# Performance work log

Hardware: AMD Instinct MI355X
Metric: run time of the kernel (lower is better)

## Reference

```python
"""Hybrid decoder trunk: DEPTH post-norm (DeepNorm) layers, each = [parallel gated token-mixer sublayer] + [SwiGLU sublayer].

Token-mixer sublayer (Griffin/Hawk-style parallel merge):
  one combined input projection x @ w_in -> [q,k,v of 8 stick-breaking heads | q,k,v of 8 MoBA heads | gate_sb | gate_moba]
  branch A: causal stick-breaking attention (no softmax, no positional encoding, strictly causal)
  branch B: MoBA block-sparse softmax attention with partial rotary (first quarter of each head dim, theta=5e5)
  each branch -> D_MODEL via its own branch projection; merged = sigmoid(g_sb)*A + sigmoid(g_moba)*B; one output projection.
Post-norm residual: x <- LayerNorm(alpha*x + sublayer(x)), alpha=(2*DEPTH)^(1/4).

Inputs: x (BATCH, SEQ, D_MODEL) float32; per-layer parameters stacked on a leading DEPTH axis.
Output: (BATCH, SEQ, D_MODEL).
"""
import jax, jax.numpy as jnp
from jax import lax
import numpy as np

D_MODEL = 1024
BATCH = 2
SEQ = 8192
DEPTH = 2

HEAD_DIM = 64
SB_HEADS = 8
MOBA_HEADS = 8
SB_WIDTH = SB_HEADS * HEAD_DIM
MOBA_WIDTH = MOBA_HEADS * HEAD_DIM
SB_Q_BLOCK = 128
MOBA_BLOCK = 256
MOBA_TOPK = 3
MOBA_Q_CHUNK = 128
ROPE_THETA = 500000.0
ROPE_DIM = HEAD_DIM // 4
D_FF = -(-8 * D_MODEL // (3 * 256)) * 256
DEEPNORM_ALPHA = (2 * DEPTH) ** 0.25
DEEPNORM_BETA = (8 * DEPTH) ** -0.25
LN_EPS = 1e-5
IN_COLS = 3 * SB_WIDTH + 3 * MOBA_WIDTH + 2 * D_MODEL


def layer_norm(x, g, b):
    xf = x.astype(jnp.float32)
    mu = jnp.mean(xf, axis=-1, keepdims=True)
    var = jnp.mean(jnp.square(xf - mu), axis=-1, keepdims=True)
    y = (xf - mu) * lax.rsqrt(var + LN_EPS) * g.astype(jnp.float32) + b.astype(jnp.float32)
    return y.astype(x.dtype)


def partial_rope(x, pos):
    half = ROPE_DIM // 2
    inv_freq = ROPE_THETA ** (-jnp.arange(0, ROPE_DIM, 2, dtype=jnp.float32) / ROPE_DIM)
    ang = pos.astype(jnp.float32)[:, None] * inv_freq[None, :]
    cos, sin = jnp.cos(ang), jnp.sin(ang)
    xf = x.astype(jnp.float32)
    x1, x2, rest = xf[..., :half], xf[..., half:ROPE_DIM], xf[..., ROPE_DIM:]
    out = jnp.concatenate([x1 * cos - x2 * sin, x2 * cos + x1 * sin, rest], axis=-1)
    return out.astype(x.dtype)


def stick_breaking_attention(q, k, v):
    B, H, S, dh = q.shape
    nblk = S // SB_Q_BLOCK
    scale = dh ** -0.5
    kpos = jnp.arange(S)
    qb = q.reshape(B, H, nblk, SB_Q_BLOCK, dh).transpose(2, 0, 1, 3, 4)

    def block(args):
        qi, i = args
        qpos = i * SB_Q_BLOCK + jnp.arange(SB_Q_BLOCK)
        z = jnp.einsum('bhqd,bhkd->bhqk', qi, k).astype(jnp.float32) * scale
        past = kpos[None, :] < qpos[:, None]
        log_keep = jnp.where(past, jax.nn.log_sigmoid(-z), 0.0)
        suffix = lax.cumsum(log_keep, axis=3, reverse=True) - log_keep
        w = jnp.where(past, jnp.exp(jax.nn.log_sigmoid(z) + suffix), 0.0)
        return jnp.einsum('bhqk,bhkd->bhqd', w.astype(v.dtype), v)

    out = lax.map(block, (qb, jnp.arange(nblk)))
    return out.transpose(1, 2, 0, 3, 4).reshape(B, H, S, dh)


def moba_attention(q, k, v):
    B, H, S, dh = q.shape
    nb = -(-S // MOBA_BLOCK)
    pad = nb * MOBA_BLOCK - S
    kp = jnp.pad(k, ((0, 0), (0, 0), (0, pad), (0, 0)))
    vp = jnp.pad(v, ((0, 0), (0, 0), (0, pad), (0, 0)))
    kb = kp.reshape(B, H, nb, MOBA_BLOCK, dh)
    vb = vp.reshape(B, H, nb, MOBA_BLOCK, dh)
    kmean = jnp.mean(kb.astype(jnp.float32), axis=3).astype(k.dtype)
    topk = min(MOBA_TOPK, nb)
    nchunk = S // MOBA_Q_CHUNK
    qc = q.reshape(B, H, nchunk, MOBA_Q_CHUNK, dh).transpose(2, 0, 1, 3, 4)
    bi = jnp.arange(B)[:, None, None, None]
    hi = jnp.arange(H)[None, :, None, None]
    blk_ids = jnp.arange(nb)
    scale = dh ** -0.5

    def chunk(args):
        qi, c = args
        qpos = c * MOBA_Q_CHUNK + jnp.arange(MOBA_Q_CHUNK)
        own = (c * MOBA_Q_CHUNK) // MOBA_BLOCK
        gate = jnp.einsum('bhqd,bhnd->bhqn', qi, kmean).astype(jnp.float32)
        gate = jnp.where(blk_ids < own, gate, -jnp.inf)
        _, idx = lax.top_k(gate, topk)
        valid = idx < own
        k_sel = kb[bi, hi, idx]
        v_sel = vb[bi, hi, idx]
        s_sel = jnp.einsum('bhqd,bhqnkd->bhqnk', qi, k_sel).astype(jnp.float32) * scale
        s_sel = jnp.where(valid[..., None], s_sel, -jnp.inf).reshape(B, H, MOBA_Q_CHUNK, topk * MOBA_BLOCK)
        k_own = lax.dynamic_slice_in_dim(kb, own, 1, axis=2)[:, :, 0]
        v_own = lax.dynamic_slice_in_dim(vb, own, 1, axis=2)[:, :, 0]
        s_own = jnp.einsum('bhqd,bhkd->bhqk', qi, k_own).astype(jnp.float32) * scale
        own_pos = own * MOBA_BLOCK + jnp.arange(MOBA_BLOCK)
        s_own = jnp.where(own_pos[None, :] <= qpos[:, None], s_own, -jnp.inf)
        p = jax.nn.softmax(jnp.concatenate([s_sel, s_own], axis=-1), axis=-1).astype(v.dtype)
        p_sel = p[..., :topk * MOBA_BLOCK].reshape(B, H, MOBA_Q_CHUNK, topk, MOBA_BLOCK)
        p_own = p[..., topk * MOBA_BLOCK:]
        return (jnp.einsum('bhqnk,bhqnkd->bhqd', p_sel, v_sel)
                + jnp.einsum('bhqk,bhkd->bhqd', p_own, v_own))

    out = lax.map(chunk, (qc, jnp.arange(nchunk)))
    return out.transpose(1, 2, 0, 3, 4).reshape(B, H, S, dh)


def heads(t, n_heads):
    B, S, _ = t.shape
    return t.reshape(B, S, n_heads, HEAD_DIM).transpose(0, 2, 1, 3)


def merge_heads(t):
    B, H, S, dh = t.shape
    return t.transpose(0, 2, 1, 3).reshape(B, S, H * dh)


def hybrid_mixer(x, w_in, w_branch_sb, w_branch_moba, w_out):
    S = x.shape[1]
    proj = x @ w_in
    cuts = np.cumsum([SB_WIDTH, SB_WIDTH, SB_WIDTH, MOBA_WIDTH, MOBA_WIDTH, MOBA_WIDTH, D_MODEL]).tolist()
    q_sb, k_sb, v_sb, q_mb, k_mb, v_mb, g_sb, g_mb = jnp.split(proj, cuts, axis=-1)
    pos = jnp.arange(S)
    o_sb = stick_breaking_attention(heads(q_sb, SB_HEADS), heads(k_sb, SB_HEADS), heads(v_sb, SB_HEADS))
    o_mb = moba_attention(partial_rope(heads(q_mb, MOBA_HEADS), pos),
                          partial_rope(heads(k_mb, MOBA_HEADS), pos),
                          heads(v_mb, MOBA_HEADS))
    branch_sb = merge_heads(o_sb) @ w_branch_sb
    branch_mb = merge_heads(o_mb) @ w_branch_moba
    merged = jax.nn.sigmoid(g_sb) * branch_sb + jax.nn.sigmoid(g_mb) * branch_mb
    return merged @ w_out


def swiglu(x, w_gate, w_up, w_down):
    return (jax.nn.silu(x @ w_gate) * (x @ w_up)) @ w_down


def setup_inputs(seed: int = 0) -> dict:
    key = jax.random.key(seed)
    ks = jax.random.split(key, 12)
    nrm = lambda k, shape, s: jax.random.normal(k, shape, jnp.float32) * s
    L = DEPTH
    return {
        "x": jax.random.normal(ks[0], (BATCH, SEQ, D_MODEL), jnp.float32),
        "w_in": nrm(ks[1], (L, D_MODEL, IN_COLS), D_MODEL ** -0.5),
        "w_branch_sb": nrm(ks[2], (L, SB_WIDTH, D_MODEL), SB_WIDTH ** -0.5),
        "w_branch_moba": nrm(ks[3], (L, MOBA_WIDTH, D_MODEL), MOBA_WIDTH ** -0.5),
        "w_out": nrm(ks[4], (L, D_MODEL, D_MODEL), D_MODEL ** -0.5 * DEEPNORM_BETA),
        "ln_mix_g": 1.0 + nrm(ks[5], (L, D_MODEL), 0.02),
        "ln_mix_b": nrm(ks[6], (L, D_MODEL), 0.02),
        "w_ffn_gate": nrm(ks[7], (L, D_MODEL, D_FF), D_MODEL ** -0.5),
        "w_ffn_up": nrm(ks[8], (L, D_MODEL, D_FF), D_MODEL ** -0.5),
        "w_ffn_down": nrm(ks[9], (L, D_FF, D_MODEL), D_FF ** -0.5 * DEEPNORM_BETA),
        "ln_ffn_g": 1.0 + nrm(ks[10], (L, D_MODEL), 0.02),
        "ln_ffn_b": nrm(ks[11], (L, D_MODEL), 0.02),
    }


def reference(x, w_in, w_branch_sb, w_branch_moba, w_out, ln_mix_g, ln_mix_b,
              w_ffn_gate, w_ffn_up, w_ffn_down, ln_ffn_g, ln_ffn_b):
    for l in range(DEPTH):
        mix = hybrid_mixer(x, w_in[l], w_branch_sb[l], w_branch_moba[l], w_out[l])
        x = layer_norm(DEEPNORM_ALPHA * x + mix, ln_mix_g[l], ln_mix_b[l])
        ffn = swiglu(x, w_ffn_gate[l], w_ffn_up[l], w_ffn_down[l])
        x = layer_norm(DEEPNORM_ALPHA * x + ffn, ln_ffn_g[l], ln_ffn_b[l])
    return x
```

## Files before the change

### kernel.hip

```cpp
#include <hip/hip_runtime.h>
#include <hip/hip_cooperative_groups.h>
#include <cstdio>
#include <cstdint>
namespace cg = cooperative_groups;

namespace pg8 {
#define PG8_LAS __attribute__((address_space(3)))
typedef unsigned short bf16_t;
typedef short bf16x8 __attribute__((ext_vector_type(8)));
typedef float f32x4 __attribute__((ext_vector_type(4)));
typedef float f32x2 __attribute__((ext_vector_type(2)));
typedef unsigned u32x4 __attribute__((ext_vector_type(4)));
constexpr int BM = 256, BK = 64, HALF = 128, HTB = HALF * BK * 2, STAGE_BYTES = 8 * HTB, NXCD = 8, WGM = 8;

__host__ __device__ __forceinline__ int lds_byte(int r, int c) { const int st = (r >> 4) * 2 + (c >> 5), rr = r & 15, cc = c & 31, ob = rr * 64 + cc * 2; return st * 1024 + (ob ^ (((ob >> 9) & 1) << 5)); }
__host__ __device__ __forceinline__ void stage_rc(int b, int& R, int& C) { const int st = b / 1024, sb = b % 1024, swz = sb ^ (((sb >> 9) & 1) << 5); R = (st >> 1) * 16 + swz / 64; C = (st & 1) * 32 + (swz % 64) / 2; }
__host__ __device__ __forceinline__ int perm32(int rho) { const int n = rho >> 4, i = rho & 15; return 8 * (i >> 2) + 4 * n + (i & 3); }

struct Unit { int pm, pn; };
struct Gemm { const bf16_t* A; const bf16_t* Bt; int M, N, K; };

struct StaticOrder {
    int nM, nN, nwg, G, c;
    __host__ __device__ void init(int M, int N, int G_, int c_) { nM = M / BM; nN = N / BM; nwg = nM * nN; G = G_; c = c_; }
    __host__ __device__ bool next(int i, Unit& u) const {
        const long L = (long)i * G + c; if (L >= nwg) return false;
        int wgid = (int)L; { const int q = nwg / NXCD, r = nwg % NXCD, xcd = wgid % NXCD, off = wgid / NXCD; wgid = (xcd < r ? xcd * (q + 1) : r * (q + 1) + (xcd - r) * q) + off; }
        const int nig = WGM * nN, gid = wgid / nig, fm = gid * WGM, gsz = (nM - fm) < WGM ? (nM - fm) : WGM;
        u.pm = fm + ((wgid % nig) % gsz); u.pn = (wgid % nig) / gsz; return true;
    }
};

__device__ __forceinline__ unsigned cvt_pk_bf16(float lo, float hi) { unsigned r; asm volatile("v_cvt_pk_bf16_f32 %0, %1, %2" : "=v"(r) : "v"(lo), "v"(hi)); return r; }
__device__ __forceinline__ float bf_lo(unsigned w) { return __uint_as_float(w << 16); }
__device__ __forceinline__ float bf_hi(unsigned w) { return __uint_as_float(w & 0xffff0000u); }
__device__ __forceinline__ float sigmoidf_(float x) { return 1.0f / (1.0f + __expf(-x)); }

typedef f32x4 Acc[2][2][4][2];

struct EpiBf16 {
    static constexpr bool PERM = true, MID = false;
    bf16_t* O; int ldc;
    __device__ __forceinline__ void mid(Acc&, const Unit&, int, int, int, int) const {}
    __device__ __forceinline__ void operator()(Acc& acc, const Unit& u, int wr, int wc, int fr, int fq) const {
        const int row0 = u.pm * BM + wr * 64 + fr, col0 = u.pn * BM + wc * 32 + 8 * fq;
#pragma unroll
        for (int ai = 0; ai < 2; ++ai)
#pragma unroll
            for (int m = 0; m < 4; ++m) { bf16_t* rowp = O + (size_t)(row0 + ai * HALF + m * 16) * ldc + col0;
#pragma unroll
                for (int bj = 0; bj < 2; ++bj) { const f32x4 v0 = acc[ai][bj][m][0], v1 = acc[ai][bj][m][1];
                    u32x4 w; w.x = cvt_pk_bf16(v0[0], v0[1]); w.y = cvt_pk_bf16(v0[2], v0[3]); w.z = cvt_pk_bf16(v1[0], v1[1]); w.w = cvt_pk_bf16(v1[2], v1[3]);
                    *(u32x4*)(rowp + bj * HALF) = w; } }
    }
};

struct EpiInProj {
    static constexpr bool PERM = true, MID = false;
    bf16_t* QK; bf16_t* G; const float* rope; float* kpart;
    __device__ __forceinline__ void mid(Acc&, const Unit&, int, int, int, int) const {}
    __device__ __forceinline__ void operator()(Acc& acc, const Unit& u, int wr, int wc, int fr, int fq) const {
        const int pn = u.pn, seg = pn >> 1;
        const int row0 = u.pm * BM + wr * 64 + fr;
        bf16_t* base = pn < 8 ? QK : G; const int colt = (pn < 8 ? pn : pn - 8) * BM;
        const int col0 = colt + wc * 32 + 8 * fq;
        const float sc = (pn < 8 && (seg == 0 || seg == 2)) ? 0.125f : 1.0f;
        const bool do_rope = pn >= 4 && pn < 8 && (wc & 1) == 0;
        const bool do_sum = pn >= 6 && pn < 8;
        f32x4 cs_[2][2];
#pragma unroll
        for (int bj = 0; bj < 2; ++bj)
#pragma unroll
            for (int n = 0; n < 2; ++n) cs_[bj][n] = (f32x4){0.f, 0.f, 0.f, 0.f};
#pragma unroll
        for (int ai = 0; ai < 2; ++ai)
#pragma unroll
            for (int m = 0; m < 4; ++m) { const int row = row0 + ai * HALF + m * 16;
                if (do_rope) { const f32x4* cs = (const f32x4*)(rope + (size_t)(row & 8191) * 16);
                    const f32x4 c0 = cs[0], c1 = cs[1], c2 = cs[2], c3 = cs[3];
                    const f32x4 cosA = {c0[0], c0[2], c1[0], c1[2]}, cosB = {c2[0], c2[2], c3[0], c3[2]}, sinA = {c0[1], c0[3], c1[1], c1[3]}, sinB = {c2[1], c2[3], c3[1], c3[3]};
#pragma unroll
                    for (int bj = 0; bj < 2; ++bj)
#pragma unroll
                        for (int n = 0; n < 2; ++n) { const f32x4 v = acc[ai][bj][m][n]; f32x4 p;
#pragma unroll
                            for (int i = 0; i < 4; ++i) p[i] = __shfl_xor(v[i], 16);
                            const f32x4 c = n == 0 ? cosA : cosB, sn = n == 0 ? sinA : sinB;
                            const f32x4 r = fq == 0 ? v * c - p * sn : v * c + p * sn;
                            if (fq < 2) acc[ai][bj][m][n] = r; } }
                bf16_t* rowp = base + (size_t)row * 2048 + col0;
#pragma unroll
                for (int bj = 0; bj < 2; ++bj) { cs_[bj][0] += acc[ai][bj][m][0]; cs_[bj][1] += acc[ai][bj][m][1];
                    const f32x4 v0 = acc[ai][bj][m][0] * sc, v1 = acc[ai][bj][m][1] * sc;
                    u32x4 w; w.x = cvt_pk_bf16(v0[0], v0[1]); w.y = cvt_pk_bf16(v0[2], v0[3]); w.z = cvt_pk_bf16(v1[0], v1[1]); w.w = cvt_pk_bf16(v1[2], v1[3]);
                    *(u32x4*)(rowp + bj * HALF) = w; }
                asm volatile("" ::: "memory"); }
        if (do_sum) {
#pragma unroll
            for (int bj = 0; bj < 2; ++bj)
#pragma unroll
                for (int n = 0; n < 2; ++n) { f32x4 s = cs_[bj][n];
#pragma unroll
                    for (int i = 0; i < 4; ++i) { float t = s[i]; t += __shfl_xor(t, 1); t += __shfl_xor(t, 2); t += __shfl_xor(t, 4); t += __shfl_xor(t, 8); s[i] = t; }
                    if (fr == 0) *(f32x4*)(kpart + ((size_t)u.pm * 2 + wr) * 512 + (pn - 6) * BM + bj * HALF + wc * 32 + 8 * fq + 4 * n) = s; }
        }
    }
};

struct EpiMerged {
    static constexpr bool PERM = true, MID = true;
    const bf16_t* G; bf16_t* O;
    __device__ __forceinline__ void mid(Acc& acc, const Unit& u, int wr, int wc, int fr_, int fq) const {
        int fr = fr_; asm volatile("" : "+v"(fr));
        const int row0 = u.pm * BM + wr * 64 + fr, col0 = u.pn * BM + wc * 32 + 8 * fq;
#pragma unroll
        for (int ai = 0; ai < 2; ++ai)
#pragma unroll
            for (int m = 0; m < 4; ++m) { const bf16_t* gp = G + (size_t)(row0 + ai * HALF + m * 16) * 2048 + col0;
#pragma unroll
                for (int bj = 0; bj < 2; ++bj) { const u32x4 a = *(const u32x4*)(gp + bj * HALF), b = *(const u32x4*)(gp + 1024 + bj * HALF);
#pragma unroll
                    for (int j = 0; j < 4; ++j) { const float a0 = bf_lo(a[j]), a1 = bf_hi(a[j]), b0 = fmaxf(bf_lo(b[j]), -60.f), b1 = fmaxf(bf_hi(b[j]), -60.f);
                        const float r0 = sigmoidf_(a0) * (1.0f + __expf(-b0)), r1 = sigmoidf_(a1) * (1.0f + __expf(-b1));
                        acc[ai][bj][m][j >> 1][(j & 1) * 2] *= r0; acc[ai][bj][m][j >> 1][(j & 1) * 2 + 1] *= r1; } }
                asm volatile("" ::: "memory"); }
    }
    __device__ __forceinline__ void operator()(Acc& acc, const Unit& u, int wr, int wc, int fr, int fq) const {
        const int row0 = u.pm * BM + wr * 64 + fr, col0 = u.pn * BM + wc * 32 + 8 * fq;
#pragma unroll
        for (int ai = 0; ai < 2; ++ai)
#pragma unroll
            for (int m = 0; m < 4; ++m) { const size_t r = (size_t)(row0 + ai * HALF + m * 16);
#pragma unroll
                for (int bj = 0; bj < 2; ++bj) { const u32x4 b = *(const u32x4*)(G + r * 2048 + 1024 + col0 + bj * HALF);
                    float o[8];
#pragma unroll
                    for (int j = 0; j < 4; ++j) { const float b0 = fmaxf(bf_lo(b[j]), -60.f), b1 = fmaxf(bf_hi(b[j]), -60.f);
                        o[2 * j] = acc[ai][bj][m][j >> 1][(j & 1) * 2] * sigmoidf_(b0); o[2 * j + 1] = acc[ai][bj][m][j >> 1][(j & 1) * 2 + 1] * sigmoidf_(b1); }
                    u32x4 w; w.x = cvt_pk_bf16(o[0], o[1]); w.y = cvt_pk_bf16(o[2], o[3]); w.z = cvt_pk_bf16(o[4], o[5]); w.w = cvt_pk_bf16(o[6], o[7]);
                    *(u32x4*)(O + r * 1024 + col0 + bj * HALF) = w; }
                asm volatile("" ::: "memory"); }
    }
};

struct EpiResid {
    static constexpr bool PERM = false, MID = false;
    const float* X; float* Y; float alpha;
    __device__ __forceinline__ void mid(Acc&, const Unit&, int, int, int, int) const {}
    __device__ __forceinline__ void operator()(Acc& acc, const Unit& u, int wr, int wc, int fr, int fq) const {
        const int row0 = u.pm * BM + wr * 64 + fr, col0 = u.pn * BM + wc * 32 + 4 * fq;
#pragma unroll
        for (int ai = 0; ai < 2; ++ai)
#pragma unroll
            for (int m = 0; m < 4; ++m) { const size_t off = (size_t)(row0 + ai * HALF + m * 16) * 1024 + col0;
#pragma unroll
                for (int bj = 0; bj < 2; ++bj)
#pragma unroll
                    for (int n = 0; n < 2; ++n) { const f32x4 x = *(const f32x4*)(X + off + bj * HALF + n * 16);
                        *(f32x4*)(Y + off + bj * HALF + n * 16) = x * alpha + acc[ai][bj][m][n]; } }
    }
};

struct EpiSwiglu {
    static constexpr bool PERM = true, MID = false;
    bf16_t* H;
    __device__ __forceinline__ void mid(Acc&, const Unit&, int, int, int, int) const {}
    __device__ __forceinline__ void operator()(Acc& acc, const Unit& u, int wr, int wc, int fr, int fq) const {
        const int row0 = u.pm * BM + wr * 64 + fr, col0 = u.pn * HALF + wc * 32 + 8 * fq;
#pragma unroll
        for (int ai = 0; ai < 2; ++ai)
#pragma unroll
            for (int m = 0; m < 4; ++m) { float o[8];
#pragma unroll
                for (int n = 0; n < 2; ++n)
#pragma unroll
                    for (int i = 0; i < 4; ++i) { const float g = acc[ai][0][m][n][i], up = acc[ai][1][m][n][i]; o[4 * n + i] = g * sigmoidf_(g) * up; }
                u32x4 w; w.x = cvt_pk_bf16(o[0], o[1]); w.y = cvt_pk_bf16(o[2], o[3]); w.z = cvt_pk_bf16(o[4], o[5]); w.w = cvt_pk_bf16(o[6], o[7]);
                *(u32x4*)(H + (size_t)(row0 + ai * HALF + m * 16) * 2816 + col0) = w; }
    }
};

template <class Epi, bool ALIGN_EPI>
__device__ __forceinline__ void gemm_phase(PG8_LAS unsigned char* lds, const Gemm g, const StaticOrder& S, const Epi& E) {
    int tid_ = threadIdx.x; asm volatile("" : "+v"(tid_));
    const int tid = tid_, wid = __builtin_amdgcn_readfirstlane(tid >> 6), lane = tid & 63, wr = wid >> 2, wc = wid & 3, fr = lane & 15, fq = lane >> 4;
    const int K = g.K, nt = K / BK;
    unsigned voffA[2], voffB[2];
#pragma unroll
    for (int i = 0; i < 2; ++i) { int R, C; stage_rc(tid * 16 + i * 8192, R, C); const int Rb = Epi::PERM ? ((R & ~31) + perm32(R & 31)) : R;
        voffA[i] = (unsigned)(R * K + C) * 2u; voffB[i] = (unsigned)(Rb * K + C) * 2u; }
    const size_t kstep = (size_t)(BK * 2);
    const size_t hstep = (size_t)HALF * K * 2;
    const size_t tstep = 2 * hstep;
    const unsigned ldsw = (unsigned)wid * 1024u;
    const int aoff = lds_byte(wr * 64 + fr, fq * 8), boff = lds_byte(wc * 32 + fr, fq * 8);
#define PG8_SA(b, h) (((b) * 2 + (h)) * HTB)
#define PG8_SB(b, h) ((4 + (b) * 2 + (h)) * HTB)
#define PG8_STAGE(bufoff, gbase, voff) do { _Pragma("unroll") for (int _i = 0; _i < 2; ++_i) \
        __builtin_amdgcn_global_load_lds((const unsigned*)((const char*)(gbase) + (voff)[_i]), (PG8_LAS unsigned*)(lds + (bufoff) + ldsw + _i * 8192), 16, 0, 0); } while (0)
#define PG8_LDA(dst, b, h) do { _Pragma("unroll") for (int m = 0; m < 4; ++m) _Pragma("unroll") for (int k = 0; k < 2; ++k) dst[m][k] = *(const PG8_LAS bf16x8*)(lds + PG8_SA(b, h) + aoff + m * 2048 + k * 1024); } while (0)
#define PG8_LDB(dst, b, h) do { _Pragma("unroll") for (int n = 0; n < 2; ++n) _Pragma("unroll") for (int k = 0; k < 2; ++k) dst[n][k] = *(const PG8_LAS bf16x8*)(lds + PG8_SB(b, h) + boff + n * 2048 + k * 1024); } while (0)
#define PG8_MMA(ai, bj, At, Bt) do { __builtin_amdgcn_s_setprio(1); _Pragma("unroll") for (int m = 0; m < 4; ++m) _Pragma("unroll") for (int n = 0; n < 2; ++n) _Pragma("unroll") for (int k = 0; k < 2; ++k) \
        acc[ai][bj][m][n] = __builtin_amdgcn_mfma_f32_16x16x32_bf16(Bt[n][k], At[m][k], acc[ai][bj][m][n], 0, 0, 0); __builtin_amdgcn_s_setprio(0); } while (0)
#define PG8_WAIT_V(n) asm volatile("s_waitcnt vmcnt(" #n ")" ::: "memory")
#define PG8_WAIT_L(n) asm volatile("s_waitcnt lgkmcnt(" #n ")" ::: "memory")
#define PG8_BAR __builtin_amdgcn_s_barrier()
#define PG8_SCHED __builtin_amdgcn_sched_barrier(0)
    Unit cur, nxt; int ui = 0;
    if (!S.next(0, cur)) return;
    Acc acc;
#pragma unroll
    for (int a = 0; a < 2; ++a)
#pragma unroll
        for (int b = 0; b < 2; ++b)
#pragma unroll
            for (int m = 0; m < 4; ++m)
#pragma unroll
                for (int n = 0; n < 2; ++n) acc[a][b][m][n] = (f32x4){0.f, 0.f, 0.f, 0.f};
    bf16x8 At[4][2], B0[2][2], B1[2][2];
    const char* cA = (const char*)g.A + (size_t)cur.pm * tstep; const char* cB = (const char*)g.Bt + (size_t)cur.pn * tstep;
    PG8_STAGE(PG8_SB(0, 0), cB, voffB); PG8_STAGE(PG8_SB(0, 1), cB + hstep, voffB); PG8_STAGE(PG8_SA(0, 0), cA, voffA); PG8_STAGE(PG8_SA(0, 1), cA + hstep, voffA);
    if (wr == 1) PG8_BAR;
    PG8_WAIT_V(2); PG8_BAR;
    PG8_STAGE(PG8_SB(1, 0), cB + kstep, voffB); PG8_STAGE(PG8_SA(1, 0), cA + kstep, voffA); PG8_STAGE(PG8_SB(1, 1), cB + hstep + kstep, voffB);
    PG8_WAIT_V(6); PG8_BAR;
    for (;;) {
        const bool has_next = S.next(ui + 1, nxt);
        const char* nA = has_next ? (const char*)g.A + (size_t)nxt.pm * tstep : cA; const char* nB = has_next ? (const char*)g.Bt + (size_t)nxt.pn * tstep : cB;
        for (int t = 0; t < nt; t += 2) {
            if constexpr (Epi::MID) { if (t == nt / 2) E.mid(acc, cur, wr, wc, fr, fq); }
            const bool last = (t == nt - 2);
            const char* a1 = cA + (size_t)(t + 1) * kstep;
            const char* a2 = last ? nA : cA + (size_t)(t + 2) * kstep; const char* b2 = last ? nB : cB + (size_t)(t + 2) * kstep;
            const char* a3 = a2 + kstep; const char* b3 = b2 + kstep;
            PG8_LDB(B0, 0, 0); PG8_LDB(B1, 0, 1); PG8_SCHED; PG8_LDA(At, 0, 0); PG8_STAGE(PG8_SA(1, 1), a1 + hstep, voffA);
            PG8_WAIT_V(8); PG8_WAIT_L(0); PG8_BAR; PG8_MMA(0, 0, At, B0); PG8_MMA(0, 1, At, B1); PG8_BAR; PG8_SCHED;
            PG8_LDA(At, 0, 1); PG8_STAGE(PG8_SB(0, 0), b2, voffB); PG8_STAGE(PG8_SB(0, 1), b2 + hstep, voffB); PG8_STAGE(PG8_SA(0, 0), a2, voffA);
            PG8_WAIT_V(8); PG8_WAIT_L(0); PG8_BAR; PG8_MMA(1, 0, At, B0); PG8_MMA(1, 1, At, B1); PG8_BAR; PG8_SCHED;
            PG8_LDB(B0, 1, 0); PG8_LDB(B1, 1, 1); PG8_SCHED; PG8_LDA(At, 1, 0); PG8_STAGE(PG8_SA(0, 1), a2 + hstep, voffA);
            PG8_WAIT_V(8); PG8_WAIT_L(0); PG8_BAR; PG8_MMA(0, 0, At, B0); PG8_MMA(0, 1, At, B1); PG8_BAR; PG8_SCHED;
            PG8_LDA(At, 1, 1); PG8_STAGE(PG8_SB(1, 0), b3, voffB); PG8_STAGE(PG8_SB(1, 1), b3 + hstep, voffB); PG8_STAGE(PG8_SA(1, 0), a3, voffA);
            PG8_WAIT_V(8); PG8_WAIT_L(0); PG8_BAR; PG8_MMA(1, 0, At, B0); PG8_MMA(1, 1, At, B1); PG8_BAR; PG8_SCHED;
        }
        if constexpr (ALIGN_EPI) { if (wr == 0) PG8_BAR; }
        E(acc, cur, wr, wc, fr, fq);
        if (!has_next) break;
#pragma unroll
        for (int a = 0; a < 2; ++a)
#pragma unroll
            for (int b = 0; b < 2; ++b)
#pragma unroll
                for (int m = 0; m < 4; ++m)
#pragma unroll
                    for (int n = 0; n < 2; ++n) acc[a][b][m][n] = (f32x4){0.f, 0.f, 0.f, 0.f};
        cur = nxt; cA = nA; cB = nB; ++ui;
        if constexpr (ALIGN_EPI) { if (wr == 1) PG8_BAR; }
    }
    PG8_WAIT_V(0);
    if constexpr (!ALIGN_EPI) { if (wr == 0) PG8_BAR; }
    PG8_BAR;
#undef PG8_SA
#undef PG8_SB
#undef PG8_STAGE
#undef PG8_LDA
#undef PG8_LDB
#undef PG8_MMA
#undef PG8_WAIT_V
#undef PG8_WAIT_L
#undef PG8_BAR
#undef PG8_SCHED
}
}

constexpr int NWAVES = 8, NTHREADS = 512;
constexpr int BATCH = 2, SEQ = 8192, D = 1024, M = BATCH * SEQ, DFF = 2816, DEPTH = 2, HD = 64, NH = 8;
constexpr int IN_COLS = 5120;
constexpr float LN_EPS = 1e-5f;
constexpr float ALPHA = 1.41421356237309515f;

typedef unsigned short bf16;
typedef unsigned v4u __attribute__((ext_vector_type(4)));
typedef float f32x4 __attribute__((ext_vector_type(4)));
#define LAS __attribute__((address_space(3)))

constexpr size_t MiB = 1u << 20;
constexpr size_t WS_W = 0, W_LAYER = 31 * MiB;
constexpr size_t WO_MAIN = 0;
constexpr size_t WO_VT = WO_MAIN + (size_t)4096 * 1024 * 2;
constexpr size_t WO_BR = WO_VT + (size_t)1024 * 1024 * 2;
constexpr size_t WO_OUT = WO_BR + (size_t)1024 * 1024 * 2;
constexpr size_t WO_GU = WO_OUT + (size_t)1024 * 1024 * 2;
constexpr size_t WO_DN = WO_GU + (size_t)5632 * 1024 * 2;
static_assert(WO_DN + (size_t)1024 * 2816 * 2 <= W_LAYER, "weights per layer");
constexpr size_t WS_XN = 62 * MiB;
constexpr size_t WS_O = WS_XN;
constexpr size_t WS_QK = 94 * MiB;
constexpr size_t WS_MG = WS_QK, WS_H = WS_QK;
constexpr size_t WS_G = 158 * MiB;
constexpr size_t WS_Y = WS_G;
constexpr size_t WS_Y2 = 182 * MiB;
constexpr size_t WS_VT = 222 * MiB;
constexpr size_t WS_ROPE = 254 * MiB;
constexpr size_t WS_KPART = WS_ROPE + 512 * 1024;
constexpr size_t WS_BAR = 255 * MiB, BAR_ZERO_BYTES = 16384;
constexpr size_t WS_END = 256 * MiB;
static_assert(WS_H + (size_t)M * DFF * 2 <= WS_Y2 && WS_Y2 + (size_t)M * D * 4 <= WS_ROPE && WS_KPART + 64 * 2 * 512 * 4 <= WS_END, "d_ws map");

constexpr int RING_BYTES = 131072, LDS_BYTES = 147456;

__device__ __forceinline__ unsigned f2bf(float f) { unsigned u = __builtin_bit_cast(unsigned, f); return (u + 0x7fffu + ((u >> 16) & 1u)) >> 16; }
__device__ __forceinline__ unsigned pk2(float lo, float hi) { return f2bf(lo) | (f2bf(hi) << 16); }
__device__ __forceinline__ float bflo(unsigned w) { return __uint_as_float(w << 16); }
__device__ __forceinline__ float bfhi(unsigned w) { return __uint_as_float(w & 0xffff0000u); }
__device__ __forceinline__ float wave_sum(float v) {
#pragma unroll
    for (int o = 1; o < 64; o <<= 1) v += __shfl_xor(v, o);
    return v;
}

__device__ __forceinline__ void transpose_item(const float* W, int N, int kb, int nb, bf16* dst, int row0, int ld, int col_off, LAS float* scr, int lane) {
    const int k0 = 64 * kb, n0 = 32 * nb;
#pragma unroll 8
    for (int i = 0; i < 32; ++i) { const int kk = 2 * i + (lane >> 5); scr[kk * 33 + (lane & 31)] = W[(size_t)(k0 + kk) * N + n0 + (lane & 31)]; }
    asm volatile("s_waitcnt lgkmcnt(0)" ::: "memory");
    const int c = lane & 7;
#pragma unroll
    for (int j = 0; j < 4; ++j) { const int n = (lane >> 3) + 8 * j; const LAS float* s = scr + (8 * c) * 33 + n;
        v4u o; o.x = pk2(s[0 * 33], s[1 * 33]); o.y = pk2(s[2 * 33], s[3 * 33]); o.z = pk2(s[4 * 33], s[5 * 33]); o.w = pk2(s[6 * 33], s[7 * 33]);
        *(v4u*)(dst + (size_t)(row0 + n) * ld + col_off + k0 + 8 * c) = o; }
    asm volatile("s_waitcnt lgkmcnt(0)" ::: "memory");
}

struct Args { const float* in[12]; float* out; unsigned char* ws; };

__device__ __forceinline__ void prologue(const Args& a, LAS unsigned char* lds, int gw, int NGW, int wave, int lane) {
    LAS float* scr = (LAS float*)(lds + wave * 16384);
    constexpr int I_IN = 16 * 160, I_BR = 8 * 32, I_OUT = 16 * 32, I_G = 16 * 88, I_DN = 44 * 32;
    constexpr int PER_LAYER = I_IN + 2 * I_BR + I_OUT + 2 * I_G + I_DN;
    for (int it = gw; it < DEPTH * PER_LAYER; it += NGW) {
        const int l = it / PER_LAYER; int r = it % PER_LAYER;
        unsigned char* wl = a.ws + WS_W + (size_t)l * W_LAYER;
        if (r < I_IN) { const int kb = r / 160, nb = r % 160, c = nb * 32;
            bf16* dst; int row0;
            if (c < 1024) { dst = (bf16*)(wl + WO_MAIN); row0 = c; }
            else if (c < 1536) { dst = (bf16*)(wl + WO_VT); row0 = c - 1024; }
            else if (c < 2560) { dst = (bf16*)(wl + WO_MAIN); row0 = c - 1536 + 1024; }
            else if (c < 3072) { dst = (bf16*)(wl + WO_VT); row0 = c - 2560 + 512; }
            else { dst = (bf16*)(wl + WO_MAIN); row0 = c - 3072 + 2048; }
            transpose_item(a.in[1] + (size_t)l * 1024 * IN_COLS, IN_COLS, kb, nb, dst, row0, 1024, 0, scr, lane); continue; }
        r -= I_IN;
        if (r < I_BR) { transpose_item(a.in[2] + (size_t)l * 512 * 1024, 1024, r / 32, r % 32, (bf16*)(wl + WO_BR), (r % 32) * 32, 1024, 0, scr, lane); continue; }
        r -= I_BR;
        if (r < I_BR) { transpose_item(a.in[3] + (size_t)l * 512 * 1024, 1024, r / 32, r % 32, (bf16*)(wl + WO_BR), (r % 32) * 32, 1024, 512, scr, lane); continue; }
        r -= I_BR;
        if (r < I_OUT) { transpose_item(a.in[4] + (size_t)l * 1024 * 1024, 1024, r / 32, r % 32, (bf16*)(wl + WO_OUT), (r % 32) * 32, 1024, 0, scr, lane); continue; }
        r -= I_OUT;
        if (r < I_G) { const int nb = r % 88, c = nb * 32; transpose_item(a.in[7] + (size_t)l * 1024 * DFF, DFF, r / 88, nb, (bf16*)(wl + WO_GU), 256 * (c / 128) + (c % 128), 1024, 0, scr, lane); continue; }
        r -= I_G;
        if (r < I_G) { const int nb = r % 88, c = nb * 32; transpose_item(a.in[8] + (size_t)l * 1024 * DFF, DFF, r / 88, nb, (bf16*)(wl + WO_GU), 256 * (c / 128) + 128 + (c % 128), 1024, 0, scr, lane); continue; }
        r -= I_G;
        transpose_item(a.in[9] + (size_t)l * DFF * 1024, 1024, r / 32, r % 32, (bf16*)(wl + WO_DN), (r % 32) * 32, DFF, 0, scr, lane);
    }
    bf16* XN = (bf16*)(a.ws + WS_XN);
    for (int m = gw; m < M; m += NGW) { const f32x4* xr = (const f32x4*)(a.in[0] + (size_t)m * D) + lane; unsigned long long* o8 = (unsigned long long*)(XN + (size_t)m * D) + lane;
#pragma unroll
        for (int j = 0; j < 4; ++j) { const f32x4 v = xr[64 * j]; o8[64 * j] = (unsigned long long)pk2(v.x, v.y) | ((unsigned long long)pk2(v.z, v.w) << 32); } }
    float* rope = (float*)(a.ws + WS_ROPE);
    for (int e = gw * 64 + lane; e < SEQ * 8; e += NGW * 64) { const int pos = e >> 3, i = e & 7;
        const double ang = (double)pos * exp(-(double)i * 0.125 * log(500000.0));
        rope[2 * e] = (float)cos(ang); rope[2 * e + 1] = (float)sin(ang); }
}

__device__ __forceinline__ void ln_phase(const float* Y, const float* gam, const float* bet, float* X, bf16* XN, int gw, int NGW, int lane_) {
    int lane = lane_; asm volatile("" : "+v"(lane));
    for (int m = gw; m < M; m += NGW) {
        const f32x4* yr = (const f32x4*)(Y + (size_t)m * D) + lane;
        f32x4 v[4]; float s = 0.f;
#pragma unroll
        for (int j = 0; j < 4; ++j) { v[j] = yr[64 * j]; s += (v[j].x + v[j].y) + (v[j].z + v[j].w); }
        const float mean = wave_sum(s) * (1.f / D); float s2 = 0.f;
#pragma unroll
        for (int j = 0; j < 4; ++j) { v[j] = v[j] - mean; s2 += (v[j].x * v[j].x + v[j].y * v[j].y) + (v[j].z * v[j].z + v[j].w * v[j].w); }
        const float rstd = 1.f / sqrtf(wave_sum(s2) * (1.f / D) + LN_EPS);
        f32x4* xo = (f32x4*)(X + (size_t)m * D) + lane; unsigned long long* o8 = (unsigned long long*)(XN + (size_t)m * D) + lane;
#pragma unroll
        for (int j = 0; j < 4; ++j) { const f32x4 g = ((const f32x4*)gam)[lane + 64 * j], b = ((const f32x4*)bet)[lane + 64 * j];
            const f32x4 o = v[j] * rstd * g + b; xo[64 * j] = o;
            o8[64 * j] = (unsigned long long)pk2(o.x, o.y) | ((unsigned long long)pk2(o.z, o.w) << 32); }
    }
}

__device__ __forceinline__ float dot8(v4u q, v4u k) {
    return bflo(q.x) * bflo(k.x) + bfhi(q.x) * bfhi(k.x) + bflo(q.y) * bflo(k.y) + bfhi(q.y) * bfhi(k.y) + bflo(q.z) * bflo(k.z) + bfhi(q.z) * bfhi(k.z) + bflo(q.w) * bflo(k.w) + bfhi(q.w) * bfhi(k.w);
}
__device__ __forceinline__ float quad_sum(float v) { v += __shfl_xor(v, 1); v += __shfl_xor(v, 2); return v; }
__device__ __forceinline__ void dots8(float* z, v4u q0, v4u q1, const bf16* krow0_) {
    const bf16* krow0 = krow0_; asm volatile("" : "+v"(krow0));
#pragma unroll
    for (int i = 0; i < 8; ++i) { const bf16* kr = krow0 + (size_t)i * 2048;
        z[i] = quad_sum(dot8(q0, *(const v4u*)kr) + dot8(q1, *(const v4u*)(kr + 8))); }
}
__device__ __forceinline__ void accum_v8(float* o, const float* w, const bf16* vcol0_) {
    const bf16* vcol0 = vcol0_; asm volatile("" : "+v"(vcol0));
#pragma unroll
    for (int d = 0; d < 16; ++d) { const v4u v = *(const v4u*)(vcol0 + (size_t)d * M);
        o[d] += w[0] * bflo(v.x) + w[1] * bfhi(v.x) + w[2] * bflo(v.y) + w[3] * bfhi(v.y) + w[4] * bflo(v.z) + w[5] * bfhi(v.z) + w[6] * bflo(v.w) + w[7] * bfhi(v.w); }
}
__device__ __forceinline__ void store_o16(const float* o, float sc, bf16* p) {
#pragma unroll
    for (int c = 0; c < 2; ++c) { v4u w; w.x = pk2(o[8 * c] * sc, o[8 * c + 1] * sc); w.y = pk2(o[8 * c + 2] * sc, o[8 * c + 3] * sc); w.z = pk2(o[8 * c + 4] * sc, o[8 * c + 5] * sc); w.w = pk2(o[8 * c + 6] * sc, o[8 * c + 7] * sc);
        *(v4u*)(p + 8 * c) = w; }
}

__device__ __forceinline__ void sb_thread(const bf16* QK, const bf16* Vt, bf16* O, int b, int h, int q, int part) {
    const size_t row = (size_t)b * SEQ + q;
    const bf16* qp = QK + row * 2048 + h * 64 + part * 16;
    const v4u q0 = *(const v4u*)qp, q1 = *(const v4u*)(qp + 8);
    float o[16];
#pragma unroll
    for (int d = 0; d < 16; ++d) o[d] = 0.f;
    float c = 0.f;
    const bf16* Kb = QK + (size_t)b * SEQ * 2048 + 512 + h * 64 + part * 16;
    const bf16* Vb = Vt + (size_t)(h * 64 + part * 16) * M + (size_t)b * SEQ;
    for (int s0 = (q - 1) & ~7; s0 >= 0 && q > 0; s0 -= 8) {
        float z[8], w[8]; dots8(z, q0, q1, Kb + (size_t)s0 * 2048);
#pragma unroll
        for (int i = 7; i >= 0; --i) {
            const float zz = z[i]; const float l1p = __logf(1.0f + __expf(-fabsf(zz)));
            const float lk = -(fmaxf(zz, 0.f) + l1p), ls = fminf(zz, 0.f) - l1p;
            const bool past = (s0 + i) < q;
            w[i] = past ? __expf(ls + c) : 0.f; c += past ? lk : 0.f; }
        accum_v8(o, w, Vb + s0);
        if (c < -88.0f) break;
    }
    store_o16(o, 1.0f, O + row * 1024 + h * 64 + part * 16);
}

__device__ __forceinline__ void moba_chunk(float* o, float& mrun, float& lrun, v4u q0, v4u q1, const bf16* Kb, const bf16* Vb, int s0, int q) {
    float z[8]; dots8(z, q0, q1, Kb + (size_t)s0 * 2048);
    float mx = -INFINITY;
#pragma unroll
    for (int i = 0; i < 8; ++i) { if (s0 + i > q) z[i] = -INFINITY; mx = fmaxf(mx, z[i]); }
    const float mnew = fmaxf(mrun, mx), al = __expf(mrun - mnew);
    float w[8], ps = 0.f;
#pragma unroll
    for (int i = 0; i < 8; ++i) { w[i] = __expf(z[i] - mnew); ps += w[i]; }
    lrun = lrun * al + ps; mrun = mnew;
#pragma unroll
    for (int d = 0; d < 16; ++d) o[d] *= al;
    accum_v8(o, w, Vb + s0);
}

__device__ __forceinline__ void moba_thread(const bf16* QK, const bf16* Vt, bf16* O, const LAS float* kmean, int b, int h, int q, int part) {
    const size_t row = (size_t)b * SEQ + q;
    const bf16* qp = QK + row * 2048 + 1024 + h * 64 + part * 16;
    const v4u q0 = *(const v4u*)qp, q1 = *(const v4u*)(qp + 8);
    const int own = q >> 8;
    float v1 = -INFINITY, v2 = -INFINITY, v3 = -INFINITY; int i1 = 0, i2 = 0, i3 = 0;
    for (int j = 0; j < own; ++j) { const LAS float* k8 = kmean + j * 64 + part * 16;
        float g = bflo(q0.x) * k8[0] + bfhi(q0.x) * k8[1] + bflo(q0.y) * k8[2] + bfhi(q0.y) * k8[3] + bflo(q0.z) * k8[4] + bfhi(q0.z) * k8[5] + bflo(q0.w) * k8[6] + bfhi(q0.w) * k8[7]
                + bflo(q1.x) * k8[8] + bfhi(q1.x) * k8[9] + bflo(q1.y) * k8[10] + bfhi(q1.y) * k8[11] + bflo(q1.z) * k8[12] + bfhi(q1.z) * k8[13] + bflo(q1.w) * k8[14] + bfhi(q1.w) * k8[15];
        g = quad_sum(g);
        if (g > v1) { v3 = v2; i3 = i2; v2 = v1; i2 = i1; v1 = g; i1 = j; }
        else if (g > v2) { v3 = v2; i3 = i2; v2 = g; i2 = j; }
        else if (g > v3) { v3 = g; i3 = j; } }
    const int nsel = own < 3 ? own : 3;
    float o[16];
#pragma unroll
    for (int d = 0; d < 16; ++d) o[d] = 0.f;
    float mrun = -INFINITY, lrun = 0.f;
    const bf16* Kb = QK + (size_t)b * SEQ * 2048 + 1536 + h * 64 + part * 16;
    const bf16* Vb = Vt + (size_t)(512 + h * 64 + part * 16) * M + (size_t)b * SEQ;
    for (int t = 0; t < nsel; ++t) { const int blk = t == 0 ? i1 : (t == 1 ? i2 : i3);
        for (int s0 = blk * 256; s0 < blk * 256 + 256; s0 += 8) moba_chunk(o, mrun, lrun, q0, q1, Kb, Vb, s0, q); }
    for (int s0 = own * 256; s0 <= q; s0 += 8) moba_chunk(o, mrun, lrun, q0, q1, Kb, Vb, s0, q);
    store_o16(o, 1.0f / lrun, O + row * 1024 + 512 + h * 64 + part * 16);
}

typedef short bf16x8_t __attribute__((ext_vector_type(8)));
typedef float f32x16 __attribute__((ext_vector_type(16)));
__device__ __forceinline__ unsigned cvtpk(float lo, float hi) { unsigned r; asm volatile("v_cvt_pk_bf16_f32 %0, %1, %2" : "=v"(r) : "v"(lo), "v"(hi)); return r; }
__device__ __forceinline__ bf16x8_t pack8(const float* w) { v4u p; p.x = cvtpk(w[0], w[1]); p.y = cvtpk(w[2], w[3]); p.z = cvtpk(w[4], w[5]); p.w = cvtpk(w[6], w[7]); return __builtin_bit_cast(bf16x8_t, p); }
constexpr float SB_STOP = -88.0f;

__device__ __forceinline__ void sb_wave(const bf16* QK, const bf16* Vt, bf16* O, int b, int h, int qt, int lane) {
    const int n = lane & 31, hi = lane >> 5;
    const size_t rowq = (size_t)b * SEQ + qt * 32 + n;
    bf16x8_t qf[4];
#pragma unroll
    for (int d0 = 0; d0 < 4; ++d0) qf[d0] = *(const bf16x8_t*)(QK + rowq * 2048 + h * 64 + 16 * d0 + 8 * hi);
    const int pr = (n & ~12) | ((n & 4) << 1) | ((n & 8) >> 1);
    const bf16* Kb = QK + ((size_t)b * SEQ + pr) * 2048 + 512 + h * 64 + 8 * hi;
    const bf16* Vb = Vt + (size_t)(h * 64 + n) * M + (size_t)b * SEQ + 8 * hi;
    f32x16 o0 = {}, o1 = {};
    float c = 0.f;
    for (int kt = qt; kt >= 0; --kt) {
        const bf16* kp = Kb + (size_t)kt * 32 * 2048;
        bf16x8_t kf[4];
#pragma unroll
        for (int d0 = 0; d0 < 4; ++d0) kf[d0] = *(const bf16x8_t*)(kp + 16 * d0);
        const bf16* vp = Vb + kt * 32;
        const bf16x8_t v00 = *(const bf16x8_t*)(vp), v01 = *(const bf16x8_t*)(vp + 16), v10 = *(const bf16x8_t*)(vp + (size_t)32 * M), v11 = *(const bf16x8_t*)(vp + (size_t)32 * M + 16);
        f32x16 s = {};
#pragma unroll
        for (int d0 = 0; d0 < 4; ++d0) s = __builtin_amdgcn_mfma_f32_32x32x16_bf16(kf[d0], qf[d0], s, 0, 0, 0);
        float lk[16], ls[16];
        const bool diag = (kt == qt);
#pragma unroll
        for (int r = 0; r < 16; ++r) { const float zz = s[r]; const float l1p = __logf(1.0f + __expf(-fabsf(zz)));
            const bool past = !diag || (16 * (r >> 3) + 8 * hi + (r & 7)) < n;
            lk[r] = past ? -(fmaxf(zz, 0.f) + l1p) : 0.f; ls[r] = past ? fminf(zz, 0.f) - l1p : -INFINITY; }
        const float G0 = ((lk[0] + lk[1]) + (lk[2] + lk[3])) + ((lk[4] + lk[5]) + (lk[6] + lk[7])), G1 = ((lk[8] + lk[9]) + (lk[10] + lk[11])) + ((lk[12] + lk[13]) + (lk[14] + lk[15]));
        const float oG0 = __shfl_xor(G0, 32), oG1 = __shfl_xor(G1, 32);
        const float tailA = c + (hi == 0 ? (oG0 + G1) + oG1 : G1 + oG1), tailB = c + (hi == 0 ? oG1 : 0.f);
        float w[16]; float run = 0.f;
#pragma unroll
        for (int r = 7; r >= 0; --r) { w[r] = __expf(ls[r] + (run + tailA)); run += lk[r]; }
        run = 0.f;
#pragma unroll
        for (int r = 15; r >= 8; --r) { w[r] = __expf(ls[r] + (run + tailB)); run += lk[r]; }
        c += (G0 + oG0) + (G1 + oG1);
        const bf16x8_t pa0 = pack8(w), pa1 = pack8(w + 8);
        o0 = __builtin_amdgcn_mfma_f32_32x32x16_bf16(v00, pa0, o0, 0, 0, 0); o0 = __builtin_amdgcn_mfma_f32_32x32x16_bf16(v01, pa1, o0, 0, 0, 0);
        o1 = __builtin_amdgcn_mfma_f32_32x32x16_bf16(v10, pa0, o1, 0, 0, 0); o1 = __builtin_amdgcn_mfma_f32_32x32x16_bf16(v11, pa1, o1, 0, 0, 0);
        if (__all(c < SB_STOP)) break;
    }
    bf16* op = O + rowq * 1024 + h * 64 + 4 * hi;
#pragma unroll
    for (int g4 = 0; g4 < 4; ++g4) {
        unsigned long long a = (unsigned long long)cvtpk(o0[4 * g4], o0[4 * g4 + 1]) | ((unsigned long long)cvtpk(o0[4 * g4 + 2], o0[4 * g4 + 3]) << 32);
        unsigned long long c1 = (unsigned long long)cvtpk(o1[4 * g4], o1[4 * g4 + 1]) | ((unsigned long long)cvtpk(o1[4 * g4 + 2], o1[4 * g4 + 3]) << 32);
        *(unsigned long long*)(op + 8 * g4) = a; *(unsigned long long*)(op + 32 + 8 * g4) = c1; }
}

constexpr float LOG2E = 1.4426950408889634f;
constexpr int ML_KM = 0, ML_CNT = 8192, ML_CTR = ML_CNT + 128, ML_NGRP = ML_CTR + 4, ML_GRP = ML_CNT + 256, ML_LIST = ML_CNT + 1024, ML_PL = ML_LIST + 32 * 256 * 2, ML_PO = ML_PL + 256 * 4 * 4, ML_END = ML_PO + 256 * 3 * 64 * 2;
static_assert(ML_END <= 131072, "MoBA LDS map");
struct Flash { float m, l; f32x16 o0, o1; };
__device__ __forceinline__ void flash_tile(Flash& st, const bf16x8_t* qf, const bf16* kp, const bf16* vp, bool diag, int n, int hi) {
    bf16x8_t kf[4];
#pragma unroll
    for (int d0 = 0; d0 < 4; ++d0) kf[d0] = *(const bf16x8_t*)(kp + 16 * d0);
    const bf16x8_t v00 = *(const bf16x8_t*)(vp), v01 = *(const bf16x8_t*)(vp + 16), v10 = *(const bf16x8_t*)(vp + (size_t)32 * M), v11 = *(const bf16x8_t*)(vp + (size_t)32 * M + 16);
    f32x16 s = {};
#pragma unroll
    for (int d0 = 0; d0 < 4; ++d0) s = __builtin_amdgcn_mfma_f32_32x32x16_bf16(kf[d0], qf[d0], s, 0, 0, 0);
    float p[16]; float tmax = -INFINITY;
#pragma unroll
    for (int r = 0; r < 16; ++r) { float v = s[r] * LOG2E; if (diag && (16 * (r >> 3) + 8 * hi + (r & 7)) > n) v = -INFINITY; p[r] = v; tmax = fmaxf(tmax, v); }
    tmax = fmaxf(tmax, __shfl_xor(tmax, 32));
    const float mnew = fmaxf(st.m, tmax), alpha = __builtin_amdgcn_exp2f(st.m - mnew);
    float rs = 0.f;
#pragma unroll
    for (int r = 0; r < 16; ++r) { p[r] = __builtin_amdgcn_exp2f(p[r] - mnew); rs += p[r]; }
    rs += __shfl_xor(rs, 32);
    st.l = st.l * alpha + rs; st.m = mnew;
    st.o0 *= alpha; st.o1 *= alpha;
    const bf16x8_t pa0 = pack8(p), pa1 = pack8(p + 8);
    st.o0 = __builtin_amdgcn_mfma_f32_32x32x16_bf16(v00, pa0, st.o0, 0, 0, 0); st.o0 = __builtin_amdgcn_mfma_f32_32x32x16_bf16(v01, pa1, st.o0, 0, 0, 0);
    st.o1 = __builtin_amdgcn_mfma_f32_32x32x16_bf16(v10, pa0, st.o1, 0, 0, 0); st.o1 = __builtin_amdgcn_mfma_f32_32x32x16_bf16(v11, pa1, st.o1, 0, 0, 0);
}
__device__ __forceinline__ void split_bf16x8(const LAS float* src, bf16x8_t& hi8, bf16x8_t& lo8) {
    float x[8], lo[8];
#pragma unroll
    for (int i = 0; i < 8; ++i) x[i] = src[i];
    v4u h; h.x = cvtpk(x[0], x[1]); h.y = cvtpk(x[2], x[3]); h.z = cvtpk(x[4], x[5]); h.w = cvtpk(x[6], x[7]);
    lo[0] = x[0] - bflo(h.x); lo[1] = x[1] - bfhi(h.x); lo[2] = x[2] - bflo(h.y); lo[3] = x[3] - bfhi(h.y); lo[4] = x[4] - bflo(h.z); lo[5] = x[5] - bfhi(h.z); lo[6] = x[6] - bflo(h.w); lo[7] = x[7] - bfhi(h.w);
    hi8 = __builtin_bit_cast(bf16x8_t, h); lo8 = pack8(lo);
}

__device__ __forceinline__ void moba_unit(const bf16* QK, const bf16* Vt, bf16* O, const float* kpart, LAS unsigned char* lds, int b, int h, int qb, int tid) {
    const int lane = tid & 63, n = lane & 31, hi = lane >> 5, w = __builtin_amdgcn_readfirstlane(tid >> 6);
    LAS float* kmean = (LAS float*)(lds + ML_KM); LAS unsigned* cnt = (LAS unsigned*)(lds + ML_CNT); LAS unsigned* ctr = (LAS unsigned*)(lds + ML_CTR); LAS unsigned* ngrp = (LAS unsigned*)(lds + ML_NGRP);
    LAS unsigned* grp = (LAS unsigned*)(lds + ML_GRP); LAS unsigned short* list = (LAS unsigned short*)(lds + ML_LIST); LAS float* partL = (LAS float*)(lds + ML_PL); LAS bf16* partO = (LAS bf16*)(lds + ML_PO);
    __syncthreads();
    if (tid < 64) cnt[tid] = 0u;
    for (int e = tid; e < 32 * 64; e += NTHREADS) { const int j = e >> 6, d = e & 63; const float* kp = kpart + ((size_t)(b * 32 + j) * 2) * 512 + h * 64 + d;
        kmean[e] = (kp[0] + kp[512]) * (1.0f / 256.0f); }
    __syncthreads();
    const int pr = (n & ~12) | ((n & 4) << 1) | ((n & 8) >> 1);
    const bf16* Kb = QK + ((size_t)b * SEQ + pr) * 2048 + 1536 + h * 64 + 8 * hi;
    const bf16* Vb = Vt + (size_t)(512 + h * 64 + n) * M + (size_t)b * SEQ + 8 * hi;
    const bf16* Qb = QK + ((size_t)b * SEQ + qb * 256) * 2048 + 1024 + h * 64 + 8 * hi;
    const int qloc = w * 32 + n;
    bf16x8_t qf[4];
#pragma unroll
    for (int d0 = 0; d0 < 4; ++d0) qf[d0] = *(const bf16x8_t*)(Qb + (size_t)qloc * 2048 + 16 * d0);
    if (qb > 0) {
        f32x16 g = {};
#pragma unroll
        for (int d0 = 0; d0 < 4; ++d0) { bf16x8_t kh, kl; split_bf16x8(kmean + n * 64 + 16 * d0 + 8 * hi, kh, kl);
            g = __builtin_amdgcn_mfma_f32_32x32x16_bf16(kh, qf[d0], g, 0, 0, 0); g = __builtin_amdgcn_mfma_f32_32x32x16_bf16(kl, qf[d0], g, 0, 0, 0); }
        float gv[16];
#pragma unroll
        for (int r = 0; r < 16; ++r) { const int j = (r & 3) + 8 * (r >> 2) + 4 * hi; gv[r] = j < qb ? g[r] : -INFINITY; }
#pragma unroll
        for (int t = 0; t < 3; ++t) {
            float bv = -INFINITY; int bj = 64;
#pragma unroll
            for (int r = 0; r < 16; ++r) { const int j = (r & 3) + 8 * (r >> 2) + 4 * hi; if (gv[r] > bv) { bv = gv[r]; bj = j; } }
            const float pv = __shfl_xor(bv, 32); const int pj = __shfl_xor(bj, 32);
            if (pv > bv || (pv == bv && pj < bj)) { bv = pv; bj = pj; }
#pragma unroll
            for (int r = 0; r < 16; ++r) { const int j = (r & 3) + 8 * (r >> 2) + 4 * hi; if (j == bj) gv[r] = -INFINITY; }
            if (hi == 0 && bv > -INFINITY) { const unsigned pos = __hip_atomic_fetch_add(cnt + bj, 1u, __ATOMIC_RELAXED, __HIP_MEMORY_SCOPE_WORKGROUP);
                list[bj * 256 + pos] = (unsigned short)(qloc | (t << 8)); }
        }
    }
    __syncthreads();
    if (w == 0) { const unsigned c = n < qb ? cnt[n] : 0u; const int ng = hi == 0 ? (int)((c + 31u) >> 5) : 0;
        int incl = ng;
#pragma unroll
        for (int o = 1; o < 32; o <<= 1) { const int t = __shfl_up(incl, o); if (n >= o) incl += t; }
        const int base = incl - ng;
        if (hi == 0) { for (int k = 0; k < ng; ++k) grp[base + k] = (unsigned)n | ((unsigned)(k * 32) << 8); if (n == 31) ngrp[0] = (unsigned)incl; } }
    Flash own; own.m = -INFINITY; own.l = 0.f; own.o0 = (f32x16){}; own.o1 = (f32x16){};
    for (int kt = 0; kt <= w; ++kt) flash_tile(own, qf, Kb + (size_t)(qb * 256 + kt * 32) * 2048, Vb + qb * 256 + kt * 32, kt == w, n, hi);
    __syncthreads();
    const unsigned NG = ngrp[0];
    for (;;) {
        unsigned gi = 0; if (lane == 0) gi = __hip_atomic_fetch_add(ctr, 1u, __ATOMIC_RELAXED, __HIP_MEMORY_SCOPE_WORKGROUP);
        gi = __builtin_amdgcn_readfirstlane(gi);
        if (gi >= NG) break;
        const unsigned ge = grp[gi]; const int j = ge & 255, start = ge >> 8; const int cj = (int)cnt[j];
        const bool valid = start + n < cj;
        const unsigned e = list[j * 256 + (valid ? start + n : start)]; const int ql = e & 255, slot = e >> 8;
        bf16x8_t qg[4];
#pragma unroll
        for (int d0 = 0; d0 < 4; ++d0) qg[d0] = *(const bf16x8_t*)(Qb + (size_t)ql * 2048 + 16 * d0);
        Flash st; st.m = -INFINITY; st.l = 0.f; st.o0 = (f32x16){}; st.o1 = (f32x16){};
        for (int kt = 0; kt < 8; ++kt) flash_tile(st, qg, Kb + (size_t)(j * 256 + kt * 32) * 2048, Vb + j * 256 + kt * 32, false, n, hi);
        if (valid) { const float il = 1.0f / st.l; LAS bf16* po = partO + (ql * 3 + slot) * 64 + 4 * hi;
#pragma unroll
            for (int g4 = 0; g4 < 4; ++g4) {
                *(LAS unsigned long long*)(po + 8 * g4) = (unsigned long long)cvtpk(st.o0[4 * g4] * il, st.o0[4 * g4 + 1] * il) | ((unsigned long long)cvtpk(st.o0[4 * g4 + 2] * il, st.o0[4 * g4 + 3] * il) << 32);
                *(LAS unsigned long long*)(po + 32 + 8 * g4) = (unsigned long long)cvtpk(st.o1[4 * g4] * il, st.o1[4 * g4 + 1] * il) | ((unsigned long long)cvtpk(st.o1[4 * g4 + 2] * il, st.o1[4 * g4 + 3] * il) << 32); }
            if (hi == 0) partL[ql * 4 + slot] = st.m + __builtin_amdgcn_logf(st.l); }
    }
    __syncthreads();
    const int nsel = qb < 3 ? qb : 3;
    const float lse_o = own.m + __builtin_amdgcn_logf(own.l);
    float ls[3]; float mx = lse_o;
#pragma unroll
    for (int t = 0; t < 3; ++t) { ls[t] = t < nsel ? partL[qloc * 4 + t] : -INFINITY; mx = fmaxf(mx, ls[t]); }
    float wo = __builtin_amdgcn_exp2f(lse_o - mx), ws_[3], tot = wo;
#pragma unroll
    for (int t = 0; t < 3; ++t) { ws_[t] = __builtin_amdgcn_exp2f(ls[t] - mx); tot += ws_[t]; }
    const float it = 1.0f / tot; wo = wo * it / own.l;
    bf16* op = O + ((size_t)b * SEQ + qb * 256 + qloc) * 1024 + 512 + h * 64 + 4 * hi;
#pragma unroll
    for (int g4 = 0; g4 < 4; ++g4) {
        float a[4], c4[4];
#pragma unroll
        for (int i = 0; i < 4; ++i) { a[i] = own.o0[4 * g4 + i] * wo; c4[i] = own.o1[4 * g4 + i] * wo; }
#pragma unroll
        for (int t = 0; t < 3; ++t) if (t < nsel) { const float wt = ws_[t] * it; const LAS bf16* po = partO + (qloc * 3 + t) * 64 + 4 * hi;
            const unsigned long long u0 = *(const LAS unsigned long long*)(po + 8 * g4), u1 = *(const LAS unsigned long long*)(po + 32 + 8 * g4);
            a[0] += wt * bflo((unsigned)u0); a[1] += wt * bfhi((unsigned)u0); a[2] += wt * bflo((unsigned)(u0 >> 32)); a[3] += wt * bfhi((unsigned)(u0 >> 32));
            c4[0] += wt * bflo((unsigned)u1); c4[1] += wt * bfhi((unsigned)u1); c4[2] += wt * bflo((unsigned)(u1 >> 32)); c4[3] += wt * bfhi((unsigned)(u1 >> 32)); }
        *(unsigned long long*)(op + 8 * g4) = (unsigned long long)cvtpk(a[0], a[1]) | ((unsigned long long)cvtpk(a[2], a[3]) << 32);
        *(unsigned long long*)(op + 32 + 8 * g4) = (unsigned long long)cvtpk(c4[0], c4[1]) | ((unsigned long long)cvtpk(c4[2], c4[3]) << 32); }
}

__device__ __forceinline__ void attn_phase_v1(const Args& a, LAS unsigned char* lds, int G) {
    const bf16* QK = (const bf16*)(a.ws + WS_QK); const bf16* Vt = (const bf16*)(a.ws + WS_VT); bf16* O = (bf16*)(a.ws + WS_O);
    const float* kpart = (const float*)(a.ws + WS_KPART);
    for (int u = blockIdx.x; u < 256; u += G) {
        int tq = threadIdx.x; asm volatile("" : "+v"(tq));
        { const int bh = u >> 4, b = bh >> 3, h = bh & 7, wv = __builtin_amdgcn_readfirstlane(tq >> 6);
          for (int i = 0; i < 2; ++i) sb_wave(QK, Vt, O, b, h, (u & 15) * 16 + wv * 2 + i, tq & 63); }
        for (int k = 0; k < 2; ++k) { const int uu = k == 0 ? u : 511 - u, bh = uu >> 5, qb = uu & 31;
            moba_unit(QK, Vt, O, kpart, lds, bh >> 3, bh & 7, qb, tq); }
    }
}

#define XB_TMO      128
#define XB_XCNT(j)  (256  + 64 * (j))
#define XB_XSUB(j)  (1280 + 64 * (j))
#define XB_XGEN(j)  (2304 + 64 * (j))
#define XB_TOP      3328
#define XB_TOPGEN   3392
#define XCD_BAR_WORDS 3456
#define XB_SPIN_CAP (1u << 18)

__device__ __forceinline__ unsigned xb_ld(unsigned* p)              { return __hip_atomic_load(p, __ATOMIC_RELAXED, __HIP_MEMORY_SCOPE_AGENT); }
__device__ __forceinline__ unsigned xb_add(unsigned* p, unsigned v) { return __hip_atomic_fetch_add(p, v, __ATOMIC_RELAXED, __HIP_MEMORY_SCOPE_AGENT); }
__device__ __forceinline__ unsigned xb_xcc_id() { return (unsigned)__builtin_amdgcn_s_getreg((3 << 11) | 20) & 0xFu; }
#define XB_SPIN(cond, bar) do { unsigned _sp = 0; while (cond) { __builtin_amdgcn_s_sleep(1); \
    if ((++_sp & 255u) == 0u) { if (xb_ld(&(bar)[XB_TMO])) break; if (_sp > XB_SPIN_CAP) { atomicAdd(&(bar)[XB_TMO], 1u); break; } } } } while (0)

struct XcdBarrier {
    unsigned* bar; unsigned x;
    volatile LAS unsigned* st;
};

__device__ __forceinline__ XcdBarrier xcd_barrier_post(unsigned* bar, volatile LAS unsigned* st) {
    XcdBarrier b; b.bar = bar; b.x = xb_xcc_id(); b.st = st;
    if (threadIdx.x == 0) (void)xb_add(&bar[XB_XCNT(b.x)], 1u);
    return b;
}
__device__ __forceinline__ void xcd_barrier_complete(unsigned* bar, unsigned x, unsigned& nloc, unsigned& nx) {
    const unsigned G = gridDim.x * gridDim.y * gridDim.z;
    unsigned sum, cnt, mine, sp = 0u;
    for (;;) {
        sum = 0u; cnt = 0u; mine = 0u;
#pragma unroll
        for (unsigned j = 0; j < 16; ++j) { const unsigned c = xb_ld(&bar[XB_XCNT(j)]); sum += c; cnt += (c > 0u) ? 1u : 0u; mine = (j == x) ? c : mine; }
        if (sum == G) break;
        __builtin_amdgcn_s_sleep(1);
        if ((++sp & 255u) == 0u) { if (xb_ld(&bar[XB_TMO])) break; if (sp > XB_SPIN_CAP) { atomicAdd(&bar[XB_TMO], 1u); break; } }
    }
    nloc = mine > 0u ? mine : 1u; nx = cnt > 0u ? cnt : 1u;
}

__device__ __forceinline__ void xcd_barrier(const XcdBarrier& b) {
    asm volatile("s_waitcnt vmcnt(0)" ::: "memory");
    __syncthreads();
    if (threadIdx.x == 0) {
        unsigned* bar = b.bar;
        __builtin_amdgcn_s_waitcnt(0);
        unsigned nloc = b.st[0], nx = b.st[1];
        if (nloc == 0u) { xcd_barrier_complete(bar, b.x, nloc, nx); b.st[0] = nloc; b.st[1] = nx; }
        const unsigned old = xb_add(&bar[XB_XSUB(b.x)], 1u);
        const unsigned gen = old / nloc;
        if (old + 1u == (gen + 1u) * nloc) {
            __builtin_amdgcn_fence(__ATOMIC_RELEASE, "agent");
            asm volatile("s_waitcnt vmcnt(0)" ::: "memory");
            const unsigned og = xb_add(&bar[XB_TOP], 1u);
            const unsigned tg = og / nx;
            if (og + 1u == (tg + 1u) * nx) xb_add(&bar[XB_TOPGEN], 1u);
            else XB_SPIN(xb_ld(&bar[XB_TOPGEN]) == tg, bar);
            __builtin_amdgcn_fence(__ATOMIC_ACQUIRE, "agent");
            xb_add(&bar[XB_XGEN(b.x)], 1u);
            asm volatile("s_waitcnt vmcnt(0)" ::: "memory");
        } else {
            XB_SPIN(xb_ld(&bar[XB_XGEN(b.x)]) == gen, bar);
            __builtin_amdgcn_fence(__ATOMIC_ACQUIRE, "agent");
            asm volatile("s_waitcnt vmcnt(0)" ::: "memory");
        }
    }
    __syncthreads();
}

#ifndef PROBE_REP
#define PROBE_REP 0
#endif
#define REP(k) for (int rep_ = 0; rep_ < (((PROBE_REP) >> (k)) & 1) + 1; ++rep_)
__global__ void __launch_bounds__(NTHREADS, 2) fwd_megakernel(Args a) {
    extern __shared__ __attribute__((aligned(16))) unsigned char lds_raw[];
    LAS unsigned char* lds = (LAS unsigned char*)lds_raw;
    cg::grid_group grid = cg::this_grid();
    if (gridDim.x == 0x7fffffffu) grid.sync();
    const int tid = threadIdx.x, lane = tid & 63, wave = __builtin_amdgcn_readfirstlane(tid >> 6);
    const int G = gridDim.x, gw = blockIdx.x * NWAVES + wave, NGW = G * NWAVES;
    unsigned char* ws = a.ws;
    bf16* XN = (bf16*)(ws + WS_XN); bf16* QK = (bf16*)(ws + WS_QK); bf16* Gt = (bf16*)(ws + WS_G); bf16* Vt = (bf16*)(ws + WS_VT); bf16* O = (bf16*)(ws + WS_O);
    bf16* MG = (bf16*)(ws + WS_MG); bf16* H = (bf16*)(ws + WS_H); float* Y = (float*)(ws + WS_Y); float* Y2 = (float*)(ws + WS_Y2);
    float* rope = (float*)(ws + WS_ROPE); float* kpart = (float*)(ws + WS_KPART);

    { volatile LAS unsigned* st = (volatile LAS unsigned*)(lds + RING_BYTES); if (tid < 4) st[tid] = 0u; }
    __syncthreads();
    (void)xcd_barrier_post((unsigned*)(ws + WS_BAR), (volatile LAS unsigned*)(lds + RING_BYTES));
#define GRID_BAR() do { XcdBarrier b_; b_.bar = (unsigned*)(a.ws + WS_BAR); b_.x = xb_xcc_id(); b_.st = (volatile LAS unsigned*)(lds + RING_BYTES); xcd_barrier(b_); } while (0)
    REP(0) prologue(a, lds, gw, NGW, wave, lane);
    GRID_BAR();

    for (int l = 0; l < DEPTH; ++l) {
        const unsigned char* wl = ws + WS_W + (size_t)l * W_LAYER;
        const float* Xres = l == 0 ? a.in[0] : a.out;
        REP(1) { pg8::Gemm g{XN, (const bf16*)(wl + WO_MAIN), M, 4096, 1024}; pg8::StaticOrder S; S.init(M, 4096, G, (int)blockIdx.x);
          pg8::EpiInProj E{QK, Gt, rope, kpart};
          pg8::gemm_phase<pg8::EpiInProj, true>(lds, g, S, E); }
        REP(1) { pg8::Gemm g{(const bf16*)(wl + WO_VT), XN, 1024, M, 1024}; pg8::StaticOrder S; S.init(1024, M, G, (int)blockIdx.x);
          pg8::EpiBf16 E{Vt, M};
          pg8::gemm_phase<pg8::EpiBf16, true>(lds, g, S, E); }
        GRID_BAR();
        REP(2) attn_phase_v1(a, lds, G);
        GRID_BAR();
        REP(3) { pg8::Gemm g{O, (const bf16*)(wl + WO_BR), M, 1024, 1024}; pg8::StaticOrder S; S.init(M, 1024, G, (int)blockIdx.x);
          pg8::EpiMerged E{Gt, MG};
          pg8::gemm_phase<pg8::EpiMerged, false>(lds, g, S, E); }
        GRID_BAR();
        REP(4) { pg8::Gemm g{MG, (const bf16*)(wl + WO_OUT), M, 1024, 1024}; pg8::StaticOrder S; S.init(M, 1024, G, (int)blockIdx.x);
          pg8::EpiResid E{Xres, Y, ALPHA};
          pg8::gemm_phase<pg8::EpiResid, false>(lds, g, S, E); }
        GRID_BAR();
        REP(5) ln_phase(Y, a.in[5] + (size_t)l * D, a.in[6] + (size_t)l * D, a.out, XN, gw, NGW, lane);
        GRID_BAR();
        REP(6) { pg8::Gemm g{XN, (const bf16*)(wl + WO_GU), M, 2 * DFF, 1024}; pg8::StaticOrder S; S.init(M, 2 * DFF, G, (int)blockIdx.x);
          pg8::EpiSwiglu E{H};
          pg8::gemm_phase<pg8::EpiSwiglu, true>(lds, g, S, E); }
        GRID_BAR();
        REP(7) { pg8::Gemm g{H, (const bf16*)(wl + WO_DN), M, 1024, DFF}; pg8::StaticOrder S; S.init(M, 1024, G, (int)blockIdx.x);
          pg8::EpiResid E{a.out, Y2, ALPHA};
          pg8::gemm_phase<pg8::EpiResid, false>(lds, g, S, E); }
        GRID_BAR();
        REP(8) ln_phase(Y2, a.in[10] + (size_t)l * D, a.in[11] + (size_t)l * D, a.out, XN, gw, NGW, lane);
        if (l + 1 < DEPTH) GRID_BAR();
        if ((PROBE_REP >> 9) & 1) for (int k = 0; k < 8; ++k) GRID_BAR();
    }
}

extern "C" void kernel_launch(void* const* d_in, const int* in_sizes, int n_in, void* d_out, int out_size, void* d_ws, size_t ws_size, hipStream_t stream) {
    static int grid = 0;
    if (grid == 0) {
        if (n_in != 12 || in_sizes[0] != M * D || out_size != M * D || ws_size < WS_END) { fprintf(stderr, "kernel_launch: unexpected problem shape (n_in %d, ws %zu); nothing launched\n", n_in, ws_size); grid = -1; return; }
        int dev = 0, cus = 0, per_cu = 0;
        if (hipGetDevice(&dev) != hipSuccess || hipDeviceGetAttribute(&cus, hipDeviceAttributeMultiprocessorCount, dev) != hipSuccess) { grid = -1; return; }
        if (hipFuncSetAttribute((const void*)fwd_megakernel, hipFuncAttributeMaxDynamicSharedMemorySize, LDS_BYTES) != hipSuccess) { fprintf(stderr, "kernel_launch: hipFuncSetAttribute failed\n"); grid = -1; return; }
        if (hipOccupancyMaxActiveBlocksPerMultiprocessor(&per_cu, (const void*)fwd_megakernel, NTHREADS, LDS_BYTES) != hipSuccess || per_cu < 1) per_cu = 1;
        (void)hipGetLastError();
        grid = cus;
        (void)per_cu;
    }
    if (grid < 0) return;
    if (hipMemsetAsync((char*)d_ws + WS_BAR, 0, BAR_ZERO_BYTES, stream) != hipSuccess) { fprintf(stderr, "kernel_launch: memset of the barrier words failed\n"); return; }
    Args a{};
    for (int i = 0; i < 12; ++i) a.in[i] = (const float*)d_in[i];
    a.out = (float*)d_out; a.ws = (unsigned char*)d_ws;
    void* args[] = {&a};
    hipError_t e = hipLaunchCooperativeKernel((const void*)fwd_megakernel, dim3(grid), dim3(NTHREADS), args, LDS_BYTES, stream);
    if (e != hipSuccess) fprintf(stderr, "cooperative launch failed: %s (grid %d)\n", hipGetErrorString(e), grid);
}
```

Before: 1.860 ms.

## Store K and V in MFMA-fragment tiled layout and prefetch next KV tile

The in-projection and V-projection epilogues now write K and V into per-head tiles laid out so that each lane's MFMA fragment is a contiguous 16-byte load. Q moves to its own 1024-wide buffer. The stick-breaking and MoBA attention loops software-prefetch the next 32-key tile into registers while computing the current one. Work units are remapped so that each XCD handles a fixed pair of heads, which should improve L2 locality. The bf16 pack now uses a compiler builtin instead of inline asm, and the unused scalar attention paths are removed. The costs are higher register pressure from the prefetch buffers and scattered epilogue stores.

Measured after the change: 1.694 ms. -8.9%, faster.

```diff
diff --git a/kernel.hip b/kernel.hip
--- a/kernel.hip
+++ b/kernel.hip
@@ -31,38 +31,43 @@
     }
 };
 
-__device__ __forceinline__ unsigned cvt_pk_bf16(float lo, float hi) { unsigned r; asm volatile("v_cvt_pk_bf16_f32 %0, %1, %2" : "=v"(r) : "v"(lo), "v"(hi)); return r; }
+typedef __bf16 bf16x2_t __attribute__((ext_vector_type(2)));
+__device__ __forceinline__ unsigned cvt_pk_bf16(float lo, float hi) { f32x2 v = {lo, hi}; bf16x2_t b = __builtin_convertvector(v, bf16x2_t); return __builtin_bit_cast(unsigned, b); }
 __device__ __forceinline__ float bf_lo(unsigned w) { return __uint_as_float(w << 16); }
 __device__ __forceinline__ float bf_hi(unsigned w) { return __uint_as_float(w & 0xffff0000u); }
 __device__ __forceinline__ float sigmoidf_(float x) { return 1.0f / (1.0f + __expf(-x)); }
 
 typedef f32x4 Acc[2][2][4][2];
 
-struct EpiBf16 {
+struct EpiVt {
     static constexpr bool PERM = true, MID = false;
-    bf16_t* O; int ldc;
+    bf16_t* Vf;
     __device__ __forceinline__ void mid(Acc&, const Unit&, int, int, int, int) const {}
     __device__ __forceinline__ void operator()(Acc& acc, const Unit& u, int wr, int wc, int fr, int fq) const {
         const int row0 = u.pm * BM + wr * 64 + fr, col0 = u.pn * BM + wc * 32 + 8 * fq;
 #pragma unroll
         for (int ai = 0; ai < 2; ++ai)
 #pragma unroll
-            for (int m = 0; m < 4; ++m) { bf16_t* rowp = O + (size_t)(row0 + ai * HALF + m * 16) * ldc + col0;
-#pragma unroll
-                for (int bj = 0; bj < 2; ++bj) { const f32x4 v0 = acc[ai][bj][m][0], v1 = acc[ai][bj][m][1];
+            for (int m = 0; m < 4; ++m) { const int r = row0 + ai * HALF + m * 16, vh = r >> 6, d = r & 63;
+#pragma unroll
+                for (int bj = 0; bj < 2; ++bj) { const int t = col0 + bj * HALF, b = t >> 13, s = t & 8191;
+                    const size_t blk = ((size_t)((vh >> 3) * 16 + b * 8 + (vh & 7)) * 256 + (s >> 5)) * 2048;
+                    const int off = (d >> 5) * 1024 + ((s >> 4) & 1) * 512 + ((s >> 3) & 1) * 256 + (d & 31) * 8;
+                    const f32x4 v0 = acc[ai][bj][m][0], v1 = acc[ai][bj][m][1];
                     u32x4 w; w.x = cvt_pk_bf16(v0[0], v0[1]); w.y = cvt_pk_bf16(v0[2], v0[3]); w.z = cvt_pk_bf16(v1[0], v1[1]); w.w = cvt_pk_bf16(v1[2], v1[3]);
-                    *(u32x4*)(rowp + bj * HALF) = w; } }
+                    *(u32x4*)(Vf + blk + off) = w; } }
     }
 };
 
 struct EpiInProj {
     static constexpr bool PERM = true, MID = false;
-    bf16_t* QK; bf16_t* G; const float* rope; float* kpart;
+    bf16_t* Q; bf16_t* Kf; bf16_t* G; const float* rope; float* kpart;
     __device__ __forceinline__ void mid(Acc&, const Unit&, int, int, int, int) const {}
     __device__ __forceinline__ void operator()(Acc& acc, const Unit& u, int wr, int wc, int fr, int fq) const {
         const int pn = u.pn, seg = pn >> 1;
         const int row0 = u.pm * BM + wr * 64 + fr;
-        bf16_t* base = pn < 8 ? QK : G; const int colt = (pn < 8 ? pn : pn - 8) * BM;
+        const bool isk = pn < 8 && (seg & 1);
+        bf16_t* base = pn < 8 ? Q : G; const int ld = pn < 8 ? 1024 : 2048; const int colt = pn < 8 ? (seg >> 1) * 512 + (pn & 1) * BM : (pn - 8) * BM;
         const int col0 = colt + wc * 32 + 8 * fq;
         const float sc = (pn < 8 && (seg == 0 || seg == 2)) ? 0.125f : 1.0f;
         const bool do_rope = pn >= 4 && pn < 8 && (wc & 1) == 0;
@@ -88,12 +93,16 @@
                             const f32x4 c = n == 0 ? cosA : cosB, sn = n == 0 ? sinA : sinB;
                             const f32x4 r = fq == 0 ? v * c - p * sn : v * c + p * sn;
                             if (fq < 2) acc[ai][bj][m][n] = r; } }
-                bf16_t* rowp = base + (size_t)row * 2048 + col0;
+                bf16_t* rowp = base + (size_t)row * ld + col0;
+                const int s_ = row & 8191, p_ = (s_ & 19) | ((s_ & 4) << 1) | ((s_ & 8) >> 1);
 #pragma unroll
                 for (int bj = 0; bj < 2; ++bj) { cs_[bj][0] += acc[ai][bj][m][0]; cs_[bj][1] += acc[ai][bj][m][1];
                     const f32x4 v0 = acc[ai][bj][m][0] * sc, v1 = acc[ai][bj][m][1] * sc;
                     u32x4 w; w.x = cvt_pk_bf16(v0[0], v0[1]); w.y = cvt_pk_bf16(v0[2], v0[3]); w.z = cvt_pk_bf16(v1[0], v1[1]); w.w = cvt_pk_bf16(v1[2], v1[3]);
-                    *(u32x4*)(rowp + bj * HALF) = w; }
+                    if (isk) { const int ck = (pn & 1) * BM + bj * HALF + wc * 32 + 8 * fq, hh = ck >> 6, d = ck & 63;
+                        const size_t blk = ((size_t)((seg >> 1) * 16 + (row >> 13) * 8 + hh) * 256 + (s_ >> 5)) * 2048;
+                        *(u32x4*)(Kf + blk + (d >> 4) * 512 + ((d >> 3) & 1) * 256 + p_ * 8) = w; }
+                    else *(u32x4*)(rowp + bj * HALF) = w; }
                 asm volatile("" ::: "memory"); }
         if (do_sum) {
 #pragma unroll
@@ -295,6 +304,7 @@
 constexpr size_t WS_XN = 62 * MiB;
 constexpr size_t WS_O = WS_XN;
 constexpr size_t WS_QK = 94 * MiB;
+constexpr size_t WS_KF = WS_QK + 32 * MiB;
 constexpr size_t WS_MG = WS_QK, WS_H = WS_QK;
 constexpr size_t WS_G = 158 * MiB;
 constexpr size_t WS_Y = WS_G;
@@ -390,117 +400,32 @@
     }
 }
 
-__device__ __forceinline__ float dot8(v4u q, v4u k) {
-    return bflo(q.x) * bflo(k.x) + bfhi(q.x) * bfhi(k.x) + bflo(q.y) * bflo(k.y) + bfhi(q.y) * bfhi(k.y) + bflo(q.z) * bflo(k.z) + bfhi(q.z) * bfhi(k.z) + bflo(q.w) * bflo(k.w) + bfhi(q.w) * bfhi(k.w);
-}
-__device__ __forceinline__ float quad_sum(float v) { v += __shfl_xor(v, 1); v += __shfl_xor(v, 2); return v; }
-__device__ __forceinline__ void dots8(float* z, v4u q0, v4u q1, const bf16* krow0_) {
-    const bf16* krow0 = krow0_; asm volatile("" : "+v"(krow0));
-#pragma unroll
-    for (int i = 0; i < 8; ++i) { const bf16* kr = krow0 + (size_t)i * 2048;
-        z[i] = quad_sum(dot8(q0, *(const v4u*)kr) + dot8(q1, *(const v4u*)(kr + 8))); }
-}
-__device__ __forceinline__ void accum_v8(float* o, const float* w, const bf16* vcol0_) {
-    const bf16* vcol0 = vcol0_; asm volatile("" : "+v"(vcol0));
-#pragma unroll
-    for (int d = 0; d < 16; ++d) { const v4u v = *(const v4u*)(vcol0 + (size_t)d * M);
-        o[d] += w[0] * bflo(v.x) + w[1] * bfhi(v.x) + w[2] * bflo(v.y) + w[3] * bfhi(v.y) + w[4] * bflo(v.z) + w[5] * bfhi(v.z) + w[6] * bflo(v.w) + w[7] * bfhi(v.w); }
-}
-__device__ __forceinline__ void store_o16(const float* o, float sc, bf16* p) {
-#pragma unroll
-    for (int c = 0; c < 2; ++c) { v4u w; w.x = pk2(o[8 * c] * sc, o[8 * c + 1] * sc); w.y = pk2(o[8 * c + 2] * sc, o[8 * c + 3] * sc); w.z = pk2(o[8 * c + 4] * sc, o[8 * c + 5] * sc); w.w = pk2(o[8 * c + 6] * sc, o[8 * c + 7] * sc);
-        *(v4u*)(p + 8 * c) = w; }
-}
-
-__device__ __forceinline__ void sb_thread(const bf16* QK, const bf16* Vt, bf16* O, int b, int h, int q, int part) {
-    const size_t row = (size_t)b * SEQ + q;
-    const bf16* qp = QK + row * 2048 + h * 64 + part * 16;
-    const v4u q0 = *(const v4u*)qp, q1 = *(const v4u*)(qp + 8);
-    float o[16];
-#pragma unroll
-    for (int d = 0; d < 16; ++d) o[d] = 0.f;
-    float c = 0.f;
-    const bf16* Kb = QK + (size_t)b * SEQ * 2048 + 512 + h * 64 + part * 16;
-    const bf16* Vb = Vt + (size_t)(h * 64 + part * 16) * M + (size_t)b * SEQ;
-    for (int s0 = (q - 1) & ~7; s0 >= 0 && q > 0; s0 -= 8) {
-        float z[8], w[8]; dots8(z, q0, q1, Kb + (size_t)s0 * 2048);
-#pragma unroll
-        for (int i = 7; i >= 0; --i) {
-            const float zz = z[i]; const float l1p = __logf(1.0f + __expf(-fabsf(zz)));
-            const float lk = -(fmaxf(zz, 0.f) + l1p), ls = fminf(zz, 0.f) - l1p;
-            const bool past = (s0 + i) < q;
-            w[i] = past ? __expf(ls + c) : 0.f; c += past ? lk : 0.f; }
-        accum_v8(o, w, Vb + s0);
-        if (c < -88.0f) break;
-    }
-    store_o16(o, 1.0f, O + row * 1024 + h * 64 + part * 16);
-}
-
-__device__ __forceinline__ void moba_chunk(float* o, float& mrun, float& lrun, v4u q0, v4u q1, const bf16* Kb, const bf16* Vb, int s0, int q) {
-    float z[8]; dots8(z, q0, q1, Kb + (size_t)s0 * 2048);
-    float mx = -INFINITY;
-#pragma unroll
-    for (int i = 0; i < 8; ++i) { if (s0 + i > q) z[i] = -INFINITY; mx = fmaxf(mx, z[i]); }
-    const float mnew = fmaxf(mrun, mx), al = __expf(mrun - mnew);
-    float w[8], ps = 0.f;
-#pragma unroll
-    for (int i = 0; i < 8; ++i) { w[i] = __expf(z[i] - mnew); ps += w[i]; }
-    lrun = lrun * al + ps; mrun = mnew;
-#pragma unroll
-    for (int d = 0; d < 16; ++d) o[d] *= al;
-    accum_v8(o, w, Vb + s0);
-}
-
-__device__ __forceinline__ void moba_thread(const bf16* QK, const bf16* Vt, bf16* O, const LAS float* kmean, int b, int h, int q, int part) {
-    const size_t row = (size_t)b * SEQ + q;
-    const bf16* qp = QK + row * 2048 + 1024 + h * 64 + part * 16;
-    const v4u q0 = *(const v4u*)qp, q1 = *(const v4u*)(qp + 8);
-    const int own = q >> 8;
-    float v1 = -INFINITY, v2 = -INFINITY, v3 = -INFINITY; int i1 = 0, i2 = 0, i3 = 0;
-    for (int j = 0; j < own; ++j) { const LAS float* k8 = kmean + j * 64 + part * 16;
-        float g = bflo(q0.x) * k8[0] + bfhi(q0.x) * k8[1] + bflo(q0.y) * k8[2] + bfhi(q0.y) * k8[3] + bflo(q0.z) * k8[4] + bfhi(q0.z) * k8[5] + bflo(q0.w) * k8[6] + bfhi(q0.w) * k8[7]
-                + bflo(q1.x) * k8[8] + bfhi(q1.x) * k8[9] + bflo(q1.y) * k8[10] + bfhi(q1.y) * k8[11] + bflo(q1.z) * k8[12] + bfhi(q1.z) * k8[13] + bflo(q1.w) * k8[14] + bfhi(q1.w) * k8[15];
-        g = quad_sum(g);
-        if (g > v1) { v3 = v2; i3 = i2; v2 = v1; i2 = i1; v1 = g; i1 = j; }
-        else if (g > v2) { v3 = v2; i3 = i2; v2 = g; i2 = j; }
-        else if (g > v3) { v3 = g; i3 = j; } }
-    const int nsel = own < 3 ? own : 3;
-    float o[16];
-#pragma unroll
-    for (int d = 0; d < 16; ++d) o[d] = 0.f;
-    float mrun = -INFINITY, lrun = 0.f;
-    const bf16* Kb = QK + (size_t)b * SEQ * 2048 + 1536 + h * 64 + part * 16;
-    const bf16* Vb = Vt + (size_t)(512 + h * 64 + part * 16) * M + (size_t)b * SEQ;
-    for (int t = 0; t < nsel; ++t) { const int blk = t == 0 ? i1 : (t == 1 ? i2 : i3);
-        for (int s0 = blk * 256; s0 < blk * 256 + 256; s0 += 8) moba_chunk(o, mrun, lrun, q0, q1, Kb, Vb, s0, q); }
-    for (int s0 = own * 256; s0 <= q; s0 += 8) moba_chunk(o, mrun, lrun, q0, q1, Kb, Vb, s0, q);
-    store_o16(o, 1.0f / lrun, O + row * 1024 + 512 + h * 64 + part * 16);
-}
-
 typedef short bf16x8_t __attribute__((ext_vector_type(8)));
 typedef float f32x16 __attribute__((ext_vector_type(16)));
-__device__ __forceinline__ unsigned cvtpk(float lo, float hi) { unsigned r; asm volatile("v_cvt_pk_bf16_f32 %0, %1, %2" : "=v"(r) : "v"(lo), "v"(hi)); return r; }
+__device__ __forceinline__ unsigned cvtpk(float lo, float hi) { return pg8::cvt_pk_bf16(lo, hi); }
 __device__ __forceinline__ bf16x8_t pack8(const float* w) { v4u p; p.x = cvtpk(w[0], w[1]); p.y = cvtpk(w[2], w[3]); p.z = cvtpk(w[4], w[5]); p.w = cvtpk(w[6], w[7]); return __builtin_bit_cast(bf16x8_t, p); }
 constexpr float SB_STOP = -88.0f;
 
-__device__ __forceinline__ void sb_wave(const bf16* QK, const bf16* Vt, bf16* O, int b, int h, int qt, int lane) {
+__device__ __forceinline__ void sb_wave(const bf16* Q, const bf16* Kf, const bf16* Vf, bf16* O, int b, int h, int qt, int lane) {
     const int n = lane & 31, hi = lane >> 5;
     const size_t rowq = (size_t)b * SEQ + qt * 32 + n;
     bf16x8_t qf[4];
 #pragma unroll
-    for (int d0 = 0; d0 < 4; ++d0) qf[d0] = *(const bf16x8_t*)(QK + rowq * 2048 + h * 64 + 16 * d0 + 8 * hi);
-    const int pr = (n & ~12) | ((n & 4) << 1) | ((n & 8) >> 1);
-    const bf16* Kb = QK + ((size_t)b * SEQ + pr) * 2048 + 512 + h * 64 + 8 * hi;
-    const bf16* Vb = Vt + (size_t)(h * 64 + n) * M + (size_t)b * SEQ + 8 * hi;
+    for (int d0 = 0; d0 < 4; ++d0) qf[d0] = *(const bf16x8_t*)(Q + rowq * 1024 + h * 64 + 16 * d0 + 8 * hi);
+    const bf16* Kb = Kf + (size_t)(b * 8 + h) * 256 * 2048 + lane * 8;
+    const bf16* Vb = Vf + (size_t)(b * 8 + h) * 256 * 2048 + lane * 8;
     f32x16 o0 = {}, o1 = {};
     float c = 0.f;
+    bf16x8_t kf[4], v00, v01, v10, v11, nk[4], n00, n01, n10, n11;
+    { const bf16* kp = Kb + (size_t)qt * 2048; const bf16* vp = Vb + (size_t)qt * 2048;
+#pragma unroll
+      for (int d0 = 0; d0 < 4; ++d0) kf[d0] = *(const bf16x8_t*)(kp + 512 * d0);
+      v00 = *(const bf16x8_t*)(vp); v01 = *(const bf16x8_t*)(vp + 512); v10 = *(const bf16x8_t*)(vp + 1024); v11 = *(const bf16x8_t*)(vp + 1536); }
     for (int kt = qt; kt >= 0; --kt) {
-        const bf16* kp = Kb + (size_t)kt * 32 * 2048;
-        bf16x8_t kf[4];
-#pragma unroll
-        for (int d0 = 0; d0 < 4; ++d0) kf[d0] = *(const bf16x8_t*)(kp + 16 * d0);
-        const bf16* vp = Vb + kt * 32;
-        const bf16x8_t v00 = *(const bf16x8_t*)(vp), v01 = *(const bf16x8_t*)(vp + 16), v10 = *(const bf16x8_t*)(vp + (size_t)32 * M), v11 = *(const bf16x8_t*)(vp + (size_t)32 * M + 16);
+        if (kt > 0) { const bf16* kp = Kb + (size_t)(kt - 1) * 2048; const bf16* vp = Vb + (size_t)(kt - 1) * 2048;
+#pragma unroll
+            for (int d0 = 0; d0 < 4; ++d0) nk[d0] = *(const bf16x8_t*)(kp + 512 * d0);
+            n00 = *(const bf16x8_t*)(vp); n01 = *(const bf16x8_t*)(vp + 512); n10 = *(const bf16x8_t*)(vp + 1024); n11 = *(const bf16x8_t*)(vp + 1536); }
         f32x16 s = {};
 #pragma unroll
         for (int d0 = 0; d0 < 4; ++d0) s = __builtin_amdgcn_mfma_f32_32x32x16_bf16(kf[d0], qf[d0], s, 0, 0, 0);
@@ -524,6 +449,9 @@
         o0 = __builtin_amdgcn_mfma_f32_32x32x16_bf16(v00, pa0, o0, 0, 0, 0); o0 = __builtin_amdgcn_mfma_f32_32x32x16_bf16(v01, pa1, o0, 0, 0, 0);
         o1 = __builtin_amdgcn_mfma_f32_32x32x16_bf16(v10, pa0, o1, 0, 0, 0); o1 = __builtin_amdgcn_mfma_f32_32x32x16_bf16(v11, pa1, o1, 0, 0, 0);
         if (__all(c < SB_STOP)) break;
+#pragma unroll
+        for (int d0 = 0; d0 < 4; ++d0) kf[d0] = nk[d0];
+        v00 = n00; v01 = n01; v10 = n10; v11 = n11;
     }
     bf16* op = O + rowq * 1024 + h * 64 + 4 * hi;
 #pragma unroll
@@ -537,14 +465,16 @@
 constexpr int ML_KM = 0, ML_CNT = 8192, ML_CTR = ML_CNT + 128, ML_NGRP = ML_CTR + 4, ML_GRP = ML_CNT + 256, ML_LIST = ML_CNT + 1024, ML_PL = ML_LIST + 32 * 256 * 2, ML_PO = ML_PL + 256 * 4 * 4, ML_END = ML_PO + 256 * 3 * 64 * 2;
 static_assert(ML_END <= 131072, "MoBA LDS map");
 struct Flash { float m, l; f32x16 o0, o1; };
-__device__ __forceinline__ void flash_tile(Flash& st, const bf16x8_t* qf, const bf16* kp, const bf16* vp, bool diag, int n, int hi) {
-    bf16x8_t kf[4];
-#pragma unroll
-    for (int d0 = 0; d0 < 4; ++d0) kf[d0] = *(const bf16x8_t*)(kp + 16 * d0);
-    const bf16x8_t v00 = *(const bf16x8_t*)(vp), v01 = *(const bf16x8_t*)(vp + 16), v10 = *(const bf16x8_t*)(vp + (size_t)32 * M), v11 = *(const bf16x8_t*)(vp + (size_t)32 * M + 16);
+struct KV { bf16x8_t k[4], v00, v01, v10, v11; };
+__device__ __forceinline__ void kv_load(KV& t, const bf16* kp, const bf16* vp) {
+#pragma unroll
+    for (int d0 = 0; d0 < 4; ++d0) t.k[d0] = *(const bf16x8_t*)(kp + 512 * d0);
+    t.v00 = *(const bf16x8_t*)(vp); t.v01 = *(const bf16x8_t*)(vp + 512); t.v10 = *(const bf16x8_t*)(vp + 1024); t.v11 = *(const bf16x8_t*)(vp + 1536);
+}
+__device__ __forceinline__ void flash_tile(Flash& st, const bf16x8_t* qf, const KV& t, bool diag, int n, int hi) {
     f32x16 s = {};
 #pragma unroll
-    for (int d0 = 0; d0 < 4; ++d0) s = __builtin_amdgcn_mfma_f32_32x32x16_bf16(kf[d0], qf[d0], s, 0, 0, 0);
+    for (int d0 = 0; d0 < 4; ++d0) s = __builtin_amdgcn_mfma_f32_32x32x16_bf16(t.k[d0], qf[d0], s, 0, 0, 0);
     float p[16]; float tmax = -INFINITY;
 #pragma unroll
     for (int r = 0; r < 16; ++r) { float v = s[r] * LOG2E; if (diag && (16 * (r >> 3) + 8 * hi + (r & 7)) > n) v = -INFINITY; p[r] = v; tmax = fmaxf(tmax, v); }
@@ -557,8 +487,16 @@
     st.l = st.l * alpha + rs; st.m = mnew;
     st.o0 *= alpha; st.o1 *= alpha;
     const bf16x8_t pa0 = pack8(p), pa1 = pack8(p + 8);
-    st.o0 = __builtin_amdgcn_mfma_f32_32x32x16_bf16(v00, pa0, st.o0, 0, 0, 0); st.o0 = __builtin_amdgcn_mfma_f32_32x32x16_bf16(v01, pa1, st.o0, 0, 0, 0);
-    st.o1 = __builtin_amdgcn_mfma_f32_32x32x16_bf16(v10, pa0, st.o1, 0, 0, 0); st.o1 = __builtin_amdgcn_mfma_f32_32x32x16_bf16(v11, pa1, st.o1, 0, 0, 0);
+    st.o0 = __builtin_amdgcn_mfma_f32_32x32x16_bf16(t.v00, pa0, st.o0, 0, 0, 0); st.o0 = __builtin_amdgcn_mfma_f32_32x32x16_bf16(t.v01, pa1, st.o0, 0, 0, 0);
+    st.o1 = __builtin_amdgcn_mfma_f32_32x32x16_bf16(t.v10, pa0, st.o1, 0, 0, 0); st.o1 = __builtin_amdgcn_mfma_f32_32x32x16_bf16(t.v11, pa1, st.o1, 0, 0, 0);
+}
+__device__ __forceinline__ void flash_run(Flash& st, const bf16x8_t* qf, const bf16* kp, const bf16* vp, int nt, bool diag_last, int n, int hi) {
+    KV cur, nxt; kv_load(cur, kp, vp);
+    for (int t = 0; t < nt; ++t) {
+        if (t + 1 < nt) kv_load(nxt, kp + (size_t)(t + 1) * 2048, vp + (size_t)(t + 1) * 2048);
+        flash_tile(st, qf, cur, diag_last && t == nt - 1, n, hi);
+        cur = nxt;
+    }
 }
 __device__ __forceinline__ void split_bf16x8(const LAS float* src, bf16x8_t& hi8, bf16x8_t& lo8) {
     float x[8], lo[8];
@@ -569,7 +507,7 @@
     hi8 = __builtin_bit_cast(bf16x8_t, h); lo8 = pack8(lo);
 }
 
-__device__ __forceinline__ void moba_unit(const bf16* QK, const bf16* Vt, bf16* O, const float* kpart, LAS unsigned char* lds, int b, int h, int qb, int tid) {
+__device__ __forceinline__ void moba_unit(const bf16* Q, const bf16* Kf, const bf16* Vf, bf16* O, const float* kpart, LAS unsigned char* lds, int b, int h, int qb, int tid) {
     const int lane = tid & 63, n = lane & 31, hi = lane >> 5, w = __builtin_amdgcn_readfirstlane(tid >> 6);
     LAS float* kmean = (LAS float*)(lds + ML_KM); LAS unsigned* cnt = (LAS unsigned*)(lds + ML_CNT); LAS unsigned* ctr = (LAS unsigned*)(lds + ML_CTR); LAS unsigned* ngrp = (LAS unsigned*)(lds + ML_NGRP);
     LAS unsigned* grp = (LAS unsigned*)(lds + ML_GRP); LAS unsigned short* list = (LAS unsigned short*)(lds + ML_LIST); LAS float* partL = (LAS float*)(lds + ML_PL); LAS bf16* partO = (LAS bf16*)(lds + ML_PO);
@@ -578,14 +516,13 @@
     for (int e = tid; e < 32 * 64; e += NTHREADS) { const int j = e >> 6, d = e & 63; const float* kp = kpart + ((size_t)(b * 32 + j) * 2) * 512 + h * 64 + d;
         kmean[e] = (kp[0] + kp[512]) * (1.0f / 256.0f); }
     __syncthreads();
-    const int pr = (n & ~12) | ((n & 4) << 1) | ((n & 8) >> 1);
-    const bf16* Kb = QK + ((size_t)b * SEQ + pr) * 2048 + 1536 + h * 64 + 8 * hi;
-    const bf16* Vb = Vt + (size_t)(512 + h * 64 + n) * M + (size_t)b * SEQ + 8 * hi;
-    const bf16* Qb = QK + ((size_t)b * SEQ + qb * 256) * 2048 + 1024 + h * 64 + 8 * hi;
+    const bf16* Kb = Kf + (size_t)(16 + b * 8 + h) * 256 * 2048 + lane * 8;
+    const bf16* Vb = Vf + (size_t)(16 + b * 8 + h) * 256 * 2048 + lane * 8;
+    const bf16* Qb = Q + ((size_t)b * SEQ + qb * 256) * 1024 + 512 + h * 64 + 8 * hi;
     const int qloc = w * 32 + n;
     bf16x8_t qf[4];
 #pragma unroll
-    for (int d0 = 0; d0 < 4; ++d0) qf[d0] = *(const bf16x8_t*)(Qb + (size_t)qloc * 2048 + 16 * d0);
+    for (int d0 = 0; d0 < 4; ++d0) qf[d0] = *(const bf16x8_t*)(Qb + (size_t)qloc * 1024 + 16 * d0);
     if (qb > 0) {
         f32x16 g = {};
 #pragma unroll
@@ -615,7 +552,7 @@
         const int base = incl - ng;
         if (hi == 0) { for (int k = 0; k < ng; ++k) grp[base + k] = (unsigned)n | ((unsigned)(k * 32) << 8); if (n == 31) ngrp[0] = (unsigned)incl; } }
     Flash own; own.m = -INFINITY; own.l = 0.f; own.o0 = (f32x16){}; own.o1 = (f32x16){};
-    for (int kt = 0; kt <= w; ++kt) flash_tile(own, qf, Kb + (size_t)(qb * 256 + kt * 32) * 2048, Vb + qb * 256 + kt * 32, kt == w, n, hi);
+    flash_run(own, qf, Kb + (size_t)(qb * 8) * 2048, Vb + (size_t)(qb * 8) * 2048, w + 1, true, n, hi);
     __syncthreads();
     const unsigned NG = ngrp[0];
     for (;;) {
@@ -627,9 +564,9 @@
         const unsigned e = list[j * 256 + (valid ? start + n : start)]; const int ql = e & 255, slot = e >> 8;
         bf16x8_t qg[4];
 #pragma unroll
-        for (int d0 = 0; d0 < 4; ++d0) qg[d0] = *(const bf16x8_t*)(Qb + (size_t)ql * 2048 + 16 * d0);
+        for (int d0 = 0; d0 < 4; ++d0) qg[d0] = *(const bf16x8_t*)(Qb + (size_t)ql * 1024 + 16 * d0);
         Flash st; st.m = -INFINITY; st.l = 0.f; st.o0 = (f32x16){}; st.o1 = (f32x16){};
-        for (int kt = 0; kt < 8; ++kt) flash_tile(st, qg, Kb + (size_t)(j * 256 + kt * 32) * 2048, Vb + j * 256 + kt * 32, false, n, hi);
+        flash_run(st, qg, Kb + (size_t)(j * 8) * 2048, Vb + (size_t)(j * 8) * 2048, 8, false, n, hi);
         if (valid) { const float il = 1.0f / st.l; LAS bf16* po = partO + (ql * 3 + slot) * 64 + 4 * hi;
 #pragma unroll
             for (int g4 = 0; g4 < 4; ++g4) {
@@ -663,14 +600,15 @@
 }
 
 __device__ __forceinline__ void attn_phase_v1(const Args& a, LAS unsigned char* lds, int G) {
-    const bf16* QK = (const bf16*)(a.ws + WS_QK); const bf16* Vt = (const bf16*)(a.ws + WS_VT); bf16* O = (bf16*)(a.ws + WS_O);
+    const bf16* Q = (const bf16*)(a.ws + WS_QK); const bf16* Kf = (const bf16*)(a.ws + WS_KF); const bf16* Vf = (const bf16*)(a.ws + WS_VT); bf16* O = (bf16*)(a.ws + WS_O);
     const float* kpart = (const float*)(a.ws + WS_KPART);
     for (int u = blockIdx.x; u < 256; u += G) {
         int tq = threadIdx.x; asm volatile("" : "+v"(tq));
-        { const int bh = u >> 4, b = bh >> 3, h = bh & 7, wv = __builtin_amdgcn_readfirstlane(tq >> 6);
-          for (int i = 0; i < 2; ++i) sb_wave(QK, Vt, O, b, h, (u & 15) * 16 + wv * 2 + i, tq & 63); }
-        for (int k = 0; k < 2; ++k) { const int uu = k == 0 ? u : 511 - u, bh = uu >> 5, qb = uu & 31;
-            moba_unit(QK, Vt, O, kpart, lds, bh >> 3, bh & 7, qb, tq); }
+        const int xcd = u & 7, slot = u >> 3;
+        { const int bh = 2 * xcd + (slot >> 4), wv = __builtin_amdgcn_readfirstlane(tq >> 6);
+          for (int i = 0; i < 2; ++i) sb_wave(Q, Kf, Vf, O, bh >> 3, bh & 7, (slot & 15) * 16 + wv * 2 + i, tq & 63); }
+        for (int k = 0; k < 2; ++k) { const int bh = 2 * xcd + k, qb = k == 0 ? slot : 31 - slot;
+            moba_unit(Q, Kf, Vf, O, kpart, lds, bh >> 3, bh & 7, qb, tq); }
     }
 }
 
@@ -769,11 +707,11 @@
         const unsigned char* wl = ws + WS_W + (size_t)l * W_LAYER;
         const float* Xres = l == 0 ? a.in[0] : a.out;
         REP(1) { pg8::Gemm g{XN, (const bf16*)(wl + WO_MAIN), M, 4096, 1024}; pg8::StaticOrder S; S.init(M, 4096, G, (int)blockIdx.x);
-          pg8::EpiInProj E{QK, Gt, rope, kpart};
+          pg8::EpiInProj E{QK, (bf16*)(ws + WS_KF), Gt, rope, kpart};
           pg8::gemm_phase<pg8::EpiInProj, true>(lds, g, S, E); }
         REP(1) { pg8::Gemm g{(const bf16*)(wl + WO_VT), XN, 1024, M, 1024}; pg8::StaticOrder S; S.init(1024, M, G, (int)blockIdx.x);
-          pg8::EpiBf16 E{Vt, M};
-          pg8::gemm_phase<pg8::EpiBf16, true>(lds, g, S, E); }
+          pg8::EpiVt E{Vt};
+          pg8::gemm_phase<pg8::EpiVt, true>(lds, g, S, E); }
         GRID_BAR();
         REP(2) attn_phase_v1(a, lds, G);
         GRID_BAR();
```
